# Performance work log

Measured on AMD Instinct MI355X. Metric: run time of the kernel, lower is better.

The kernel has to match this reference:

```python
"""Hybrid decoder trunk: 2 layers of Hymba-style parallel head groups with an
mLSTM matrix-memory group (xLSTM) and a short gated convolution group (LFM2),
each followed by a dense SwiGLU FFN. 16 learned meta tokens are prepended
before layer 1 and dropped after the final RMSNorm.

Inputs : x (BATCH, SEQ, D_MODEL) float32 plus per-layer parameters (leading DEPTH axis).
Output : (BATCH, SEQ, D_MODEL)
"""
import jax, jax.numpy as jnp
from jax import lax
import numpy as np

D_MODEL = 2048
BATCH = 8
SEQ = 2048
DEPTH = 2

N_META = 16
MLSTM_W = D_MODEL // 2
CONV_W = D_MODEL - MLSTM_W
MLSTM_HEADS = 4
DV = MLSTM_W // MLSTM_HEADS
DQK = DV // 2
QK_W = MLSTM_HEADS * DQK
CHUNK = 64
CONV_K = 3
D_FF = -(-8 * D_MODEL // (3 * 256)) * 256
GATE_CAP = 15.0
EPS = 1e-6
SPLIT_SIZES = (QK_W, QK_W, MLSTM_W, MLSTM_W, MLSTM_HEADS, MLSTM_HEADS, CONV_W, CONV_W, CONV_W)
D_IN = sum(SPLIT_SIZES)


def rmsnorm(x, w):
    xf = x.astype(jnp.float32)
    y = xf * lax.rsqrt(jnp.mean(xf * xf, axis=-1, keepdims=True) + EPS)
    return (y * w.astype(jnp.float32)).astype(x.dtype)


def mlstm_chunkwise(q, k, v, log_i, log_f):
    """Stabilised chunkwise-parallel mLSTM.
    q, k: [B,H,T,DQK]; v: [B,H,T,DV]; log_i, log_f: [B,H,T]; T multiple of CHUNK.
    Returns h_tilde = (C_t q_t) / max(|n_t . q_t|, 1)  [B,H,T,DV]."""
    b_, h_, t_, _ = q.shape
    nc = t_ // CHUNK

    def to_chunks(a):
        return jnp.moveaxis(a.reshape(a.shape[:2] + (nc, CHUNK) + a.shape[3:]), 2, 0)

    causal = jnp.tril(jnp.ones((CHUNK, CHUNK), dtype=bool))

    def step(carry, inp):
        c_st, n_st, m_st = carry
        qb, kb, vb, li, lf = inp
        b = jnp.cumsum(lf, axis=-1)
        dmat = jnp.where(causal, b[..., :, None] - b[..., None, :] + li[..., None, :], -jnp.inf)
        inter = b + m_st[..., None]
        m_t = jnp.maximum(inter, jnp.max(dmat, axis=-1))
        w_inter = jnp.exp(inter - m_t)
        s_w = jnp.einsum('bhtd,bhsd->bhts', qb, kb) * jnp.exp(dmat - m_t[..., None])
        num = (w_inter[..., None] * jnp.einsum('bhtd,bhde->bhte', qb, c_st)
               + jnp.einsum('bhts,bhse->bhte', s_w, vb))
        den = w_inter * jnp.einsum('bhtd,bhd->bht', qb, n_st) + jnp.sum(s_w, axis=-1)
        h = num / jnp.maximum(jnp.abs(den), jnp.exp(-m_t))[..., None]
        b_end = b[..., -1]
        decay = b_end[..., None] - b + li
        m_new = jnp.maximum(b_end + m_st, jnp.max(decay, axis=-1))
        w_old = jnp.exp(b_end + m_st - m_new)
        w_in = jnp.exp(decay - m_new[..., None])
        c_new = w_old[..., None, None] * c_st + jnp.einsum('bhs,bhsd,bhse->bhde', w_in, kb, vb)
        n_new = w_old[..., None] * n_st + jnp.einsum('bhs,bhsd->bhd', w_in, kb)
        return (c_new, n_new, m_new), h

    init = (jnp.zeros((b_, h_, q.shape[-1], v.shape[-1]), jnp.float32),
            jnp.zeros((b_, h_, q.shape[-1]), jnp.float32),
            jnp.zeros((b_, h_), jnp.float32))
    _, hs = lax.scan(step, init, tuple(map(to_chunks, (q, k, v, log_i, log_f))))
    return jnp.moveaxis(hs, 0, 2).reshape(b_, h_, t_, v.shape[-1])


def mlstm_group(q, k, v, i_raw, f_raw):
    """q,k: [B,L,H,DQK]; v: [B,L,H,DV]; i_raw,f_raw: [B,L,H]. Meta tokens form a
    leading partial chunk: inert positions are prepended so real frames start on a
    chunk boundary."""
    seq_len = q.shape[1]
    pad_front = (-N_META) % CHUNK
    pad_back = (-(pad_front + seq_len)) % CHUNK
    tr = lambda a: jnp.moveaxis(a.astype(jnp.float32), 1, 2)
    q, k, v = tr(q) * (DQK ** -0.5), tr(k), tr(v)
    log_i = tr(GATE_CAP * jnp.tanh(i_raw.astype(jnp.float32) / GATE_CAP))
    log_f = jax.nn.log_sigmoid(tr(GATE_CAP * jnp.tanh(f_raw.astype(jnp.float32) / GATE_CAP)))
    pad4 = ((0, 0), (0, 0), (pad_front, pad_back), (0, 0))
    pad3 = ((0, 0), (0, 0), (pad_front, pad_back))
    q, k, v = jnp.pad(q, pad4), jnp.pad(k, pad4), jnp.pad(v, pad4)
    log_i = jnp.pad(log_i, pad3, constant_values=-jnp.inf)
    log_f = jnp.pad(log_f, pad3)
    h = mlstm_chunkwise(q, k, v, log_i, log_f)
    return h[:, :, pad_front:pad_front + seq_len]


def short_conv_group(u, gate_b, gate_c, conv_w):
    """y = B * causal_depthwise_conv3(C * u); u, gates: [B,L,CONV_W]; conv_w: [CONV_K, CONV_W]."""
    a = gate_c * u
    seq_len = a.shape[1]
    ap = jnp.pad(a, ((0, 0), (CONV_K - 1, 0), (0, 0)))
    conv = sum(ap[:, j:j + seq_len] * conv_w[j] for j in range(CONV_K))
    return gate_b * conv


def setup_inputs(seed: int = 0) -> dict:
    key = jax.random.key(seed)
    ks = jax.random.split(key, 14)
    nrm = lambda k, shape, s: jax.random.normal(k, shape, jnp.float32) * s
    gain = lambda k, shape: 1.0 + 0.02 * jax.random.normal(k, shape, jnp.float32)
    b_i = nrm(ks[4], (DEPTH, MLSTM_HEADS), 0.1)
    b_f = 3.0 + nrm(ks[5], (DEPTH, MLSTM_HEADS), 0.5)
    return {
        "x": nrm(ks[0], (BATCH, SEQ, D_MODEL), 1.0),
        "meta_tokens": nrm(ks[1], (N_META, D_MODEL), 1.0),
        "norm_mix_w": gain(ks[2], (DEPTH, D_MODEL)),
        "w_in": nrm(ks[3], (DEPTH, D_MODEL, D_IN), D_MODEL ** -0.5),
        "b_gates": jnp.concatenate([b_i, b_f], axis=-1),
        "conv_w": nrm(ks[6], (DEPTH, CONV_K, CONV_W), CONV_K ** -0.5),
        "mlstm_norm_w": gain(ks[7], (DEPTH, MLSTM_W)),
        "w_out": nrm(ks[8], (DEPTH, D_MODEL, D_MODEL), D_MODEL ** -0.5),
        "norm_ffn_w": gain(ks[9], (DEPTH, D_MODEL)),
        "w_gate": nrm(ks[10], (DEPTH, D_MODEL, D_FF), D_MODEL ** -0.5),
        "w_up": nrm(ks[11], (DEPTH, D_MODEL, D_FF), D_MODEL ** -0.5),
        "w_down": nrm(ks[12], (DEPTH, D_FF, D_MODEL), D_FF ** -0.5),
        "norm_final_w": gain(ks[13], (D_MODEL,)),
    }


def reference(x, meta_tokens, norm_mix_w, w_in, b_gates, conv_w, mlstm_norm_w, w_out,
              norm_ffn_w, w_gate, w_up, w_down, norm_final_w):
    bsz = x.shape[0]
    meta = jnp.broadcast_to(meta_tokens.astype(x.dtype)[None], (bsz, N_META, D_MODEL))
    h = jnp.concatenate([meta, x], axis=1)
    seq_len = h.shape[1]
    split_points = np.cumsum(SPLIT_SIZES)[:-1].tolist()
    for l in range(DEPTH):
        hn = rmsnorm(h, norm_mix_w[l])
        proj = hn @ w_in[l]
        q, k, v, og, ig, fg, u, gb, gc = jnp.split(proj, split_points, axis=-1)
        ig = ig + b_gates[l, :MLSTM_HEADS]
        fg = fg + b_gates[l, MLSTM_HEADS:]
        hm = mlstm_group(q.reshape(bsz, seq_len, MLSTM_HEADS, DQK),
                         k.reshape(bsz, seq_len, MLSTM_HEADS, DQK),
                         v.reshape(bsz, seq_len, MLSTM_HEADS, DV), ig, fg)
        hm = rmsnorm(hm, mlstm_norm_w[l].reshape(MLSTM_HEADS, 1, DV))
        hm = jnp.moveaxis(hm, 1, 2).reshape(bsz, seq_len, MLSTM_W).astype(h.dtype)
        hm = jax.nn.sigmoid(og) * hm
        hc = short_conv_group(u, gb, gc, conv_w[l])
        h = h + jnp.concatenate([hm, hc], axis=-1) @ w_out[l]
        hf = rmsnorm(h, norm_ffn_w[l])
        h = h + (jax.nn.silu(hf @ w_gate[l]) * (hf @ w_up[l])) @ w_down[l]
    out = rmsnorm(h, norm_final_w)
    return out[:, N_META:]
```

## Files before the change

### kernel.hip

```cpp
#include <hip/hip_runtime.h>
#include <hip/hip_cooperative_groups.h>
#include <cstdio>
#include <cstdint>
namespace cg = cooperative_groups;
namespace pg8 {
#define PG8_LAS __attribute__((address_space(3)))
typedef unsigned short bf16_t;
typedef short bf16x8 __attribute__((ext_vector_type(8)));
typedef float f32x4 __attribute__((ext_vector_type(4)));
typedef unsigned u32x4 __attribute__((ext_vector_type(4)));
constexpr int BM = 256, BK = 64, HALF = 128, HTB = HALF * BK * 2  , STAGE_BYTES = 8 * HTB, NXCD = 8, WGM = 8;

__host__ __device__ __forceinline__ int lds_byte(int r, int c) { const int st = (r >> 4) * 2 + (c >> 5), rr = r & 15, cc = c & 31, ob = rr * 64 + cc * 2; return st * 1024 + (ob ^ (((ob >> 9) & 1) << 5)); }
__host__ __device__ __forceinline__ void stage_rc(int b, int& R, int& C) { const int st = b / 1024, sb = b % 1024, swz = sb ^ (((sb >> 9) & 1) << 5); R = (st >> 1) * 16 + swz / 64; C = (st & 1) * 32 + (swz % 64) / 2; }
__host__ __device__ __forceinline__ int perm32(int rho) { const int n = rho >> 4, i = rho & 15; return 8 * (i >> 2) + 4 * n + (i & 3); }

struct Unit { int pm, pn; };
struct Gemm { const bf16_t* A; const bf16_t* Bt; int M, N, K; };

struct StaticOrder {
    int nM, nN, nwg, G, c;
    __host__ __device__ void init(int M, int N, int G_, int c_) { nM = M / BM; nN = N / BM; nwg = nM * nN; G = G_; c = c_; }
    __host__ __device__ bool next(int i, Unit& u) const {
        const long L = (long)i * G + c; if (L >= nwg) return false;
        int wgid = (int)L; { const int q = nwg / NXCD, r = nwg % NXCD, xcd = wgid % NXCD, off = wgid / NXCD; wgid = (xcd < r ? xcd * (q + 1) : r * (q + 1) + (xcd - r) * q) + off; }
        const int nig = WGM * nN, gid = wgid / nig, fm = gid * WGM, gsz = (nM - fm) < WGM ? (nM - fm) : WGM;
        u.pm = fm + ((wgid % nig) % gsz); u.pn = (wgid % nig) / gsz; return true;
    }
    __device__ __forceinline__ void a_ready(const Unit&) const {}
    __device__ __forceinline__ void done(const Unit&) const {}
};
__device__ __forceinline__ unsigned cvt_pk_bf16(float lo, float hi) { unsigned r; asm volatile("v_cvt_pk_bf16_f32 %0, %1, %2" : "=v"(r) : "v"(lo), "v"(hi)); return r; }
typedef float f32x2 __attribute__((ext_vector_type(2)));
template <class Epi, class Sched, bool ALIGN_EPI = false, bool SP2 = false>
__device__ __forceinline__ void gemm_phase(PG8_LAS unsigned char* lds, const Gemm g, const Sched& S, const Epi& E, const int wave_in) {
    int tid_; asm volatile("v_mbcnt_lo_u32_b32 %0, -1, 0\n\tv_mbcnt_hi_u32_b32 %0, -1, %0" : "=v"(tid_)); tid_ += wave_in * 64;
    const int tid = tid_, wid = __builtin_amdgcn_readfirstlane(tid >> 6), lane = tid & 63, wr = wid >> 2, wc = wid & 3, fr = lane & 15, fq = lane >> 4;
    const int K = g.K, nt = K / BK;
    unsigned voffA[2], voffB[2];
#pragma unroll
    for (int i = 0; i < 2; ++i) { int R, C; stage_rc(tid * 16 + i * 8192, R, C); const int Rb = Epi::PERM ? ((R & ~31) + perm32(R & 31)) : R;
        voffA[i] = (unsigned)(R * K + C) * 2u; voffB[i] = (unsigned)(Rb * K + C) * 2u; }
    const size_t kstep = (size_t)(BK * 2);
    const size_t hstep = (size_t)HALF * K * 2;
    const size_t tstep = 2 * hstep;
    const unsigned ldsw = (unsigned)wid * 1024u;
    const int aoff = lds_byte(wr * 64 + fr, fq * 8), boff = lds_byte(wc * 32 + fr, fq * 8);
#define PG8_SA(b, h) (((b) * 2 + (h)) * HTB)
#define PG8_SB(b, h) ((4 + (b) * 2 + (h)) * HTB)
#define PG8_STAGE(bufoff, gbase, voff) do { _Pragma("unroll") for (int _i = 0; _i < 2; ++_i) \
        __builtin_amdgcn_global_load_lds((const unsigned*)((const char*)(gbase) + (voff)[_i]), (PG8_LAS unsigned*)(lds + (bufoff) + ldsw + _i * 8192), 16, 0, 0); } while (0)
#define PG8_LDA(dst, b, h) do { _Pragma("unroll") for (int m = 0; m < 4; ++m) _Pragma("unroll") for (int k = 0; k < 2; ++k) dst[m][k] = *(const PG8_LAS bf16x8*)(lds + PG8_SA(b, h) + aoff + m * 2048 + k * 1024); } while (0)
#define PG8_LDB(dst, b, h) do { _Pragma("unroll") for (int n = 0; n < 2; ++n) _Pragma("unroll") for (int k = 0; k < 2; ++k) dst[n][k] = *(const PG8_LAS bf16x8*)(lds + PG8_SB(b, h) + boff + n * 2048 + k * 1024); } while (0)
#define PG8_MMA(ai, bj, At, Bt) do { __builtin_amdgcn_s_setprio(1); _Pragma("unroll") for (int m = 0; m < 4; ++m) _Pragma("unroll") for (int n = 0; n < 2; ++n) _Pragma("unroll") for (int k = 0; k < 2; ++k) \
        acc[ai][bj][m][n] = __builtin_amdgcn_mfma_f32_16x16x32_bf16(Bt[n][k], At[m][k], acc[ai][bj][m][n], 0, 0, 0); __builtin_amdgcn_s_setprio(0); } while (0)
#define PG8_WAIT_V(n) asm volatile("s_waitcnt vmcnt(" #n ")" ::: "memory")
#define PG8_WAIT_L(n) asm volatile("s_waitcnt lgkmcnt(" #n ")" ::: "memory")
#define PG8_BAR __builtin_amdgcn_s_barrier()
#define PG8_SCHED __builtin_amdgcn_sched_barrier(0)
    Unit cur, nxt; int ui = 0;
    if (!S.next(0, cur)) return;
    f32x4 acc[2][2][4][2];
#pragma unroll
    for (int a = 0; a < 2; ++a)
#pragma unroll
        for (int b = 0; b < 2; ++b)
#pragma unroll
            for (int m = 0; m < 4; ++m)
#pragma unroll
                for (int n = 0; n < 2; ++n) acc[a][b][m][n] = (f32x4){0.f, 0.f, 0.f, 0.f};
    bf16x8 At[4][2], B0[2][2], B1[2][2];
    const char* cA = (const char*)g.A + (size_t)cur.pm * tstep; const char* cB = (const char*)g.Bt + (size_t)cur.pn * tstep;
    S.a_ready(cur);
    if constexpr (SP2) {
        PG8_STAGE(PG8_SB(0, 0), cB, voffB); PG8_STAGE(PG8_SB(0, 1), cB + hstep, voffB); PG8_STAGE(PG8_SA(0, 0), cA, voffA); PG8_STAGE(PG8_SA(0, 1), cA + hstep, voffA);
        if (wr == 1) PG8_BAR;
        PG8_WAIT_V(2); PG8_BAR;
        PG8_STAGE(PG8_SB(1, 0), cB + kstep, voffB); PG8_STAGE(PG8_SA(1, 0), cA + kstep, voffA); PG8_STAGE(PG8_SB(1, 1), cB + hstep + kstep, voffB);
        PG8_WAIT_V(6); PG8_BAR;
    } else {
        PG8_STAGE(PG8_SB(0, 0), cB, voffB); PG8_STAGE(PG8_SA(0, 0), cA, voffA); PG8_STAGE(PG8_SB(0, 1), cB + hstep, voffB); PG8_STAGE(PG8_SA(0, 1), cA + hstep, voffA);
        if (wr == 1) PG8_BAR;
        PG8_WAIT_V(4); PG8_BAR;
        PG8_STAGE(PG8_SB(1, 0), cB + kstep, voffB); PG8_STAGE(PG8_SA(1, 0), cA + kstep, voffA); PG8_STAGE(PG8_SB(1, 1), cB + hstep + kstep, voffB);
        PG8_WAIT_V(6); PG8_BAR;
    }
    for (;;) {
        const bool has_next = S.next(ui + 1, nxt);
        const char* nA = has_next ? (const char*)g.A + (size_t)nxt.pm * tstep : cA; const char* nB = has_next ? (const char*)g.Bt + (size_t)nxt.pn * tstep : cB;
        for (int t = 0; t < nt; t += 2) {
            const bool last = (t == nt - 2);
            const char* a1 = cA + (size_t)(t + 1) * kstep;
            const char* a2 = last ? nA : cA + (size_t)(t + 2) * kstep; const char* b2 = last ? nB : cB + (size_t)(t + 2) * kstep;
            const char* a3 = a2 + kstep; const char* b3 = b2 + kstep;
            if (last && has_next) S.a_ready(nxt);
            if constexpr (SP2) {
            PG8_LDB(B0, 0, 0); PG8_LDB(B1, 0, 1); PG8_SCHED; PG8_LDA(At, 0, 0); PG8_STAGE(PG8_SA(1, 1), a1 + hstep, voffA);
            PG8_WAIT_V(8); PG8_WAIT_L(0); PG8_BAR; PG8_MMA(0, 0, At, B0); PG8_MMA(0, 1, At, B1); PG8_BAR; PG8_SCHED;
            PG8_LDA(At, 0, 1); PG8_STAGE(PG8_SB(0, 0), b2, voffB); PG8_STAGE(PG8_SB(0, 1), b2 + hstep, voffB); PG8_STAGE(PG8_SA(0, 0), a2, voffA);
            PG8_WAIT_V(8); PG8_WAIT_L(0); PG8_BAR; PG8_MMA(1, 0, At, B0); PG8_MMA(1, 1, At, B1); PG8_BAR; PG8_SCHED;
            PG8_LDB(B0, 1, 0); PG8_LDB(B1, 1, 1); PG8_SCHED; PG8_LDA(At, 1, 0); PG8_STAGE(PG8_SA(0, 1), a2 + hstep, voffA);
            PG8_WAIT_V(8); PG8_WAIT_L(0); PG8_BAR; PG8_MMA(0, 0, At, B0); PG8_MMA(0, 1, At, B1); PG8_BAR; PG8_SCHED;
            PG8_LDA(At, 1, 1); PG8_STAGE(PG8_SB(1, 0), b3, voffB); PG8_STAGE(PG8_SB(1, 1), b3 + hstep, voffB); PG8_STAGE(PG8_SA(1, 0), a3, voffA);
            PG8_WAIT_V(8); PG8_WAIT_L(0); PG8_BAR; PG8_MMA(1, 0, At, B0); PG8_MMA(1, 1, At, B1); PG8_BAR; PG8_SCHED;
            } else {
            PG8_LDB(B0, 0, 0); PG8_SCHED; PG8_LDA(At, 0, 0); PG8_STAGE(PG8_SA(1, 1), a1 + hstep, voffA);
            PG8_WAIT_L(8); PG8_BAR; PG8_WAIT_L(0); PG8_MMA(0, 0, At, B0); PG8_BAR; PG8_SCHED;
            PG8_LDB(B1, 0, 1); PG8_STAGE(PG8_SB(0, 0), b2, voffB);
            PG8_BAR; PG8_WAIT_L(0); PG8_MMA(0, 1, At, B1); PG8_BAR;
            PG8_LDA(At, 0, 1); PG8_STAGE(PG8_SA(0, 0), a2, voffA);
            PG8_BAR; PG8_WAIT_L(0); PG8_MMA(1, 0, At, B0); PG8_BAR; PG8_SCHED;
            PG8_STAGE(PG8_SB(0, 1), b2 + hstep, voffB);
            PG8_WAIT_V(6); PG8_BAR; PG8_MMA(1, 1, At, B1); PG8_BAR;
            PG8_LDB(B0, 1, 0); PG8_SCHED; PG8_LDA(At, 1, 0); PG8_STAGE(PG8_SA(0, 1), a2 + hstep, voffA);
            PG8_WAIT_L(8); PG8_BAR; PG8_WAIT_L(0); PG8_MMA(0, 0, At, B0); PG8_BAR; PG8_SCHED;
            PG8_LDB(B1, 1, 1); PG8_STAGE(PG8_SB(1, 0), b3, voffB);
            PG8_BAR; PG8_WAIT_L(0); PG8_MMA(0, 1, At, B1); PG8_BAR;
            PG8_LDA(At, 1, 1); PG8_STAGE(PG8_SA(1, 0), a3, voffA);
            PG8_BAR; PG8_WAIT_L(0); PG8_MMA(1, 0, At, B0); PG8_BAR; PG8_SCHED;
            PG8_STAGE(PG8_SB(1, 1), b3 + hstep, voffB);
            PG8_WAIT_V(6); PG8_BAR; PG8_MMA(1, 1, At, B1); PG8_BAR;
            }
        }
        if constexpr (ALIGN_EPI) { if (wr == 0) PG8_BAR; }
        if constexpr (!Epi::AFTER_DRAIN) { E(acc, cur, wr, wc, fr, fq); S.done(cur); }
        if (!has_next) break;
#pragma unroll
        for (int a = 0; a < 2; ++a)
#pragma unroll
            for (int b = 0; b < 2; ++b)
#pragma unroll
                for (int m = 0; m < 4; ++m)
#pragma unroll
                    for (int n = 0; n < 2; ++n) acc[a][b][m][n] = (f32x4){0.f, 0.f, 0.f, 0.f};
        cur = nxt; cA = nA; cB = nB; ++ui;
        if constexpr (ALIGN_EPI) { if (wr == 1) PG8_BAR; }
    }
    PG8_WAIT_V(0);
    if constexpr (!ALIGN_EPI) { if (wr == 0) PG8_BAR; }
    PG8_BAR;
    if constexpr (Epi::AFTER_DRAIN) { E.fused(acc, cur, wr, wc, fr, fq, lds, wid, lane); S.done(cur); }
#undef PG8_SA
#undef PG8_SB
#undef PG8_STAGE
#undef PG8_LDA
#undef PG8_LDB
#undef PG8_MMA
#undef PG8_WAIT_V
#undef PG8_WAIT_L
#undef PG8_BAR
#undef PG8_SCHED
}
}

#define LAS __attribute__((address_space(3)))
typedef unsigned short bf16_t;
typedef short bf16x8 __attribute__((ext_vector_type(8)));
typedef short s16x4 __attribute__((ext_vector_type(4)));
typedef float f32x4 __attribute__((ext_vector_type(4)));
typedef unsigned u32x4 __attribute__((ext_vector_type(4)));
typedef unsigned u32x2 __attribute__((ext_vector_type(2)));

constexpr int D = 2048, NB = 8, SEQ = 2048, NMETA = 16, NHEAD = 4, DV = 256, DQK = 128;
constexpr int MREAL = NB * SEQ;
constexpr int MMETA = NB * NMETA;
constexpr int MTOT = MREAL + MMETA;
constexpr int MPAD = 16640;
constexpr int DIN = 6152, NPROJ = 6144, DFF = 5632, NGU = 2 * DFF;
constexpr int C_Q = 0, C_K = 512, C_V = 1024, C_OG = 2048, C_U = 3072, C_GB = 4096, C_GC = 5120;
constexpr float EPS = 1e-6f, GATE_CAP = 15.0f;
constexpr int NCHUNK = 33;

constexpr size_t MiB = 1u << 20;
constexpr size_t SZ_WT_IN = (size_t)NPROJ * D * 2, SZ_WT_OUT = (size_t)D * D * 2, SZ_WT_GU = (size_t)NGU * D * 2, SZ_WT_DN = (size_t)D * DFF * 2;
constexpr size_t WS_WT_IN = 0, WS_WT_OUT = 48 * MiB, WS_WT_GU = 64 * MiB, WS_WT_DN = 152 * MiB;
constexpr size_t WS_XA = 196 * MiB;
constexpr size_t WS_PROJ = 261 * MiB;
constexpr size_t WS_NUM = 456 * MiB;
constexpr size_t WS_HMETA = 489 * MiB;
constexpr size_t WS_LI = 491 * MiB, WS_LF = WS_LI + MiB / 2, WS_DEN = 492 * MiB, WS_MT = WS_DEN + MiB / 2;
constexpr size_t WS_CTL = 493 * MiB, CTL_BYTES = 65536;
constexpr size_t WS_END = 494 * MiB;
static_assert(2 * SZ_WT_IN <= WS_WT_OUT - WS_WT_IN && 2 * SZ_WT_OUT <= WS_WT_GU - WS_WT_OUT && 2 * SZ_WT_GU <= WS_WT_DN - WS_WT_GU && 2 * SZ_WT_DN <= WS_XA - WS_WT_DN, "ws map");
static_assert((size_t)MPAD * D * 2 <= WS_PROJ - WS_XA && (size_t)MPAD * NPROJ * 2 <= WS_NUM - WS_PROJ && (size_t)MPAD * 1024 * 2 <= WS_HMETA - WS_NUM, "ws map");

constexpr int LDS_BYTES = 147456;
constexpr int NWAVES = 8, NTHREADS = 512;

__device__ __forceinline__ unsigned cvt_pk(float lo, float hi) { unsigned r; asm volatile("v_cvt_pk_bf16_f32 %0, %1, %2" : "=v"(r) : "v"(lo), "v"(hi)); return r; }
__device__ __forceinline__ float bf2f(unsigned short b) { return __uint_as_float(((unsigned)b) << 16); }
__device__ __forceinline__ float bflo(unsigned w) { return __uint_as_float(w << 16); }
__device__ __forceinline__ float bfhi(unsigned w) { return __uint_as_float(w & 0xffff0000u); }
__device__ __forceinline__ float wave_sum(float v) {
#pragma unroll
    for (int o = 1; o < 64; o <<= 1) v += __shfl_xor(v, o);
    return v;
}
__device__ __forceinline__ float wave_max(float v) {
#pragma unroll
    for (int o = 1; o < 64; o <<= 1) v = fmaxf(v, __shfl_xor(v, o));
    return v;
}

struct Args {
    const float *x, *meta, *nmw, *win, *bg, *cw, *mnw, *wout, *nfw, *wg, *wu, *wd, *nfin;
    float* out; unsigned char* ws; int ph_lo, ph_hi;
};
static_assert(sizeof(Args) == 15 * 8 + 8, "Args has no padding");

__device__ __forceinline__ float* hrow(const Args& a, int m) { return m < MREAL ? a.out + (size_t)m * D : (float*)(a.ws + WS_HMETA) + (size_t)(m - MREAL) * D; }

struct EpiProj {
    static constexpr bool PERM = true, AFTER_DRAIN = false;
    bf16_t* O;
    __device__ __forceinline__ void operator()(const f32x4 (&acc)[2][2][4][2], const pg8::Unit& u, int wr, int wc, int fr, int fq) const {
        const int row0 = u.pm * 256 + wr * 64 + fr, colt = u.pn * 256;
        const float sc = (colt < C_K) ? 0.08838834764831845f : 1.0f;
        const int col0 = colt + wc * 32 + 8 * fq;
#pragma unroll
        for (int ai = 0; ai < 2; ++ai)
#pragma unroll
            for (int m = 0; m < 4; ++m) { bf16_t* rowp = O + (size_t)(row0 + ai * 128 + m * 16) * NPROJ + col0;
#pragma unroll
                for (int bj = 0; bj < 2; ++bj) { const f32x4 v0 = acc[ai][bj][m][0] * sc, v1 = acc[ai][bj][m][1] * sc;
                    u32x4 w; w.x = cvt_pk(v0[0], v0[1]); w.y = cvt_pk(v0[2], v0[3]); w.z = cvt_pk(v1[0], v1[1]); w.w = cvt_pk(v1[2], v1[3]);
                    *(u32x4*)(rowp + bj * 128) = w; } }
    }
};
struct EpiResid {
    static constexpr bool PERM = false, AFTER_DRAIN = false;
    float* out; float* hmeta;
    __device__ __forceinline__ void operator()(const f32x4 (&acc)[2][2][4][2], const pg8::Unit& u, int wr, int wc, int fr, int fq) const {
        float* hb = (u.pm < MREAL / 256) ? out + (size_t)u.pm * 256 * D : hmeta;
        const int r0 = wr * 64 + fr, col0 = u.pn * 256 + wc * 32 + 4 * fq;
#pragma unroll
        for (int ai = 0; ai < 2; ++ai)
#pragma unroll
            for (int m = 0; m < 4; ++m) { float* rowp = hb + (size_t)(r0 + ai * 128 + m * 16) * D + col0;
                f32x4 old[2][2];
#pragma unroll
                for (int bj = 0; bj < 2; ++bj)
#pragma unroll
                    for (int n = 0; n < 2; ++n) old[bj][n] = *(const f32x4*)(rowp + bj * 128 + n * 16);
#pragma unroll
                for (int bj = 0; bj < 2; ++bj)
#pragma unroll
                    for (int n = 0; n < 2; ++n) *(f32x4*)(rowp + bj * 128 + n * 16) = old[bj][n] + acc[ai][bj][m][n];
            }
    }
};
struct EpiSwiglu {
    static constexpr bool PERM = true, AFTER_DRAIN = false;
    bf16_t* O;
    __device__ __forceinline__ void operator()(const f32x4 (&acc)[2][2][4][2], const pg8::Unit& u, int wr, int wc, int fr, int fq) const {
        const int row0 = u.pm * 256 + wr * 64 + fr, col0 = u.pn * 128 + wc * 32 + 8 * fq;
#pragma unroll
        for (int ai = 0; ai < 2; ++ai)
#pragma unroll
            for (int m = 0; m < 4; ++m) { bf16_t* rowp = O + (size_t)(row0 + ai * 128 + m * 16) * DFF + col0;
                float r[8];
#pragma unroll
                for (int n = 0; n < 2; ++n)
#pragma unroll
                    for (int j = 0; j < 4; ++j) { const float g = acc[ai][0][m][n][j], up = acc[ai][1][m][n][j]; r[n * 4 + j] = g * up * __builtin_amdgcn_rcpf(1.0f + __expf(-g)); }
                u32x4 w; w.x = cvt_pk(r[0], r[1]); w.y = cvt_pk(r[2], r[3]); w.z = cvt_pk(r[4], r[5]); w.w = cvt_pk(r[6], r[7]);
                *(u32x4*)rowp = w; }
    }
};

#define RLX_AGENT __ATOMIC_RELAXED, __HIP_MEMORY_SCOPE_AGENT
#define XB_TMO      128
#define XB_XCNT(j)  (256  + 64 * (j))
#define XB_XSUB(j)  (1280 + 64 * (j))
#define XB_XGEN(j)  (2304 + 64 * (j))
#define XB_TOP      3328
#define XB_TOPGEN   3392
#define XCD_BAR_WORDS 3456
#define XB_SPIN_CAP (1u << 18)

__device__ __forceinline__ unsigned xb_ld(unsigned* p)              { return __hip_atomic_load(p, __ATOMIC_RELAXED, __HIP_MEMORY_SCOPE_AGENT); }
__device__ __forceinline__ unsigned xb_add(unsigned* p, unsigned v) { return __hip_atomic_fetch_add(p, v, __ATOMIC_RELAXED, __HIP_MEMORY_SCOPE_AGENT); }
__device__ __forceinline__ unsigned xb_xcc_id() { return (unsigned)__builtin_amdgcn_s_getreg((3 << 11) | 20) & 0xFu; }
#define XB_SPIN(cond, bar) do { unsigned _sp = 0; while (cond) { __builtin_amdgcn_s_sleep(1); \
    if ((++_sp & 255u) == 0u) { if (xb_ld(&(bar)[XB_TMO])) break; if (_sp > XB_SPIN_CAP) { atomicAdd(&(bar)[XB_TMO], 1u); break; } } } } while (0)

struct XcdBarrier {
    unsigned* bar; unsigned x;
    volatile LAS unsigned* st;
};

__device__ __forceinline__ XcdBarrier xcd_barrier_post(unsigned* bar, volatile LAS unsigned* st) {
    XcdBarrier b; b.bar = bar; b.x = xb_xcc_id(); b.st = st;
    if (threadIdx.x == 0) (void)xb_add(&bar[XB_XCNT(b.x)], 1u);
    return b;
}
__device__ __forceinline__ void xcd_barrier_complete(unsigned* bar, unsigned x, unsigned& nloc, unsigned& nx) {
    const unsigned G = gridDim.x * gridDim.y * gridDim.z;
    unsigned sum, cnt, mine, sp = 0u;
    for (;;) {
        sum = 0u; cnt = 0u; mine = 0u;
#pragma unroll
        for (unsigned j = 0; j < 16; ++j) { const unsigned c = xb_ld(&bar[XB_XCNT(j)]); sum += c; cnt += (c > 0u) ? 1u : 0u; mine = (j == x) ? c : mine; }
        if (sum == G) break;
        __builtin_amdgcn_s_sleep(1);
        if ((++sp & 255u) == 0u) { if (xb_ld(&bar[XB_TMO])) break; if (sp > XB_SPIN_CAP) { atomicAdd(&bar[XB_TMO], 1u); break; } }
    }
    nloc = mine > 0u ? mine : 1u; nx = cnt > 0u ? cnt : 1u;
}

__device__ __forceinline__ void xcd_barrier(const XcdBarrier& b) {
    asm volatile("s_waitcnt vmcnt(0)" ::: "memory");
    __syncthreads();
    if (threadIdx.x == 0) {
        unsigned* bar = b.bar;
        __builtin_amdgcn_s_waitcnt(0);
        unsigned nloc = b.st[0], nx = b.st[1];
        if (nloc == 0u) { xcd_barrier_complete(bar, b.x, nloc, nx); b.st[0] = nloc; b.st[1] = nx; }
        const unsigned old = xb_add(&bar[XB_XSUB(b.x)], 1u);
        const unsigned gen = old / nloc;
        if (old + 1u == (gen + 1u) * nloc) {
            __builtin_amdgcn_fence(__ATOMIC_RELEASE, "agent");
            asm volatile("s_waitcnt vmcnt(0)" ::: "memory");
            const unsigned og = xb_add(&bar[XB_TOP], 1u);
            const unsigned tg = og / nx;
            if (og + 1u == (tg + 1u) * nx) xb_add(&bar[XB_TOPGEN], 1u);
            else XB_SPIN(xb_ld(&bar[XB_TOPGEN]) == tg, bar);
            __builtin_amdgcn_fence(__ATOMIC_ACQUIRE, "agent");
            xb_add(&bar[XB_XGEN(b.x)], 1u);
            asm volatile("s_waitcnt vmcnt(0)" ::: "memory");
        } else {
            XB_SPIN(xb_ld(&bar[XB_XGEN(b.x)]) == gen, bar);
            __builtin_amdgcn_fence(__ATOMIC_ACQUIRE, "agent");
            asm volatile("s_waitcnt vmcnt(0)" ::: "memory");
        }
    }
    __syncthreads();
}


__device__ __forceinline__ void tr_item(const float* W, int ldw, int k0, int src_n0, bf16_t* WT, int K, int dst_row0, LAS float* scr, int lane) {
#pragma unroll 8
    for (int i = 0; i < 32; ++i) { const int kk = 2 * i + (lane >> 5); scr[kk * 33 + (lane & 31)] = W[(size_t)(k0 + kk) * ldw + src_n0 + (lane & 31)]; }
    asm volatile("s_waitcnt lgkmcnt(0)" ::: "memory");
    const int c = lane & 7;
#pragma unroll
    for (int j = 0; j < 4; ++j) { const int n = (lane >> 3) + 8 * j; const LAS float* s = scr + (8 * c) * 33 + n;
        u32x4 o; o.x = cvt_pk(s[0 * 33], s[1 * 33]); o.y = cvt_pk(s[2 * 33], s[3 * 33]); o.z = cvt_pk(s[4 * 33], s[5 * 33]); o.w = cvt_pk(s[6 * 33], s[7 * 33]);
        *(u32x4*)(WT + (size_t)(dst_row0 + n) * K + k0 + 8 * c) = o; }
    asm volatile("s_waitcnt lgkmcnt(0)" ::: "memory");
}
__device__ __forceinline__ void weights_phase(const Args& a, LAS unsigned char* lds, int wave, int lane) {
    LAS float* scr = (LAS float*)(lds + wave * 16384);
    const int gw = blockIdx.x * NWAVES + wave, NGW = gridDim.x * NWAVES;
    constexpr int I_IN = 32 * 192, I_OUT = 32 * 64, I_G = 32 * 176, I_DN = 88 * 64, I_LAYER = I_IN + I_OUT + 2 * I_G + I_DN;
    for (int it = gw; it < 2 * I_LAYER; it += NGW) {
        const int l = it / I_LAYER; int r = it - l * I_LAYER;
        if (r < I_IN) { const int kb = r / 192, nb = r % 192, d0 = nb * 32; tr_item(a.win + (size_t)l * D * DIN, DIN, kb * 64, d0 + (d0 >= 3072 ? 8 : 0), (bf16_t*)(a.ws + WS_WT_IN + l * SZ_WT_IN), D, d0, scr, lane); continue; } r -= I_IN;
        if (r < I_OUT) { const int kb = r / 64, nb = r % 64; tr_item(a.wout + (size_t)l * D * D, D, kb * 64, nb * 32, (bf16_t*)(a.ws + WS_WT_OUT + l * SZ_WT_OUT), D, nb * 32, scr, lane); continue; } r -= I_OUT;
        if (r < I_G) { const int kb = r / 176, nb = r % 176, n0 = nb * 32; tr_item(a.wg + (size_t)l * D * DFF, DFF, kb * 64, n0, (bf16_t*)(a.ws + WS_WT_GU + l * SZ_WT_GU), D, (n0 >> 7) * 256 + (n0 & 127), scr, lane); continue; } r -= I_G;
        if (r < I_G) { const int kb = r / 176, nb = r % 176, n0 = nb * 32; tr_item(a.wu + (size_t)l * D * DFF, DFF, kb * 64, n0, (bf16_t*)(a.ws + WS_WT_GU + l * SZ_WT_GU), D, (n0 >> 7) * 256 + 128 + (n0 & 127), scr, lane); continue; } r -= I_G;
        { const int kb = r / 64, nb = r % 64; tr_item(a.wd + (size_t)l * DFF * D, D, kb * 64, nb * 32, (bf16_t*)(a.ws + WS_WT_DN + l * SZ_WT_DN), DFF, nb * 32, scr, lane); }
    }
}

template <int MODE>
__device__ __forceinline__ void norm_phase(const Args& a, int layer, LAS unsigned char* lds, int wave, int lane) {
    const float* nw = MODE <= 1 ? a.nmw + layer * D : (MODE == 2 ? a.nfw + layer * D : a.nfin);
    LAS float* WG = (LAS float*)lds;
    if (MODE <= 1) {
        const float* wsrc = a.win + (size_t)layer * D * DIN + 3072;
        for (int k = wave * 64 + lane; k < D; k += NTHREADS) { const f32x4 g0 = *(const f32x4*)(wsrc + (size_t)k * DIN), g1 = *(const f32x4*)(wsrc + (size_t)k * DIN + 4);
            WG[0 * D + k] = g0[0]; WG[1 * D + k] = g0[1]; WG[2 * D + k] = g0[2]; WG[3 * D + k] = g0[3]; WG[4 * D + k] = g1[0]; WG[5 * D + k] = g1[1]; WG[6 * D + k] = g1[2]; WG[7 * D + k] = g1[3]; }
        __syncthreads();
    }
    bf16_t* XA = (bf16_t*)(a.ws + WS_XA); float* LI = (float*)(a.ws + WS_LI); float* LF = (float*)(a.ws + WS_LF);
    const int gw = blockIdx.x * NWAVES + wave, NGW = gridDim.x * NWAVES;
    f32x4 w[8];
#pragma unroll
    for (int j = 0; j < 8; ++j) w[j] = *((const f32x4*)nw + lane + 64 * j);
    for (int m = gw; m < (MODE == 3 ? MREAL : MTOT); m += NGW) {
        const float* src = MODE == 0 ? (m < MREAL ? a.x + (size_t)m * D : a.meta + (size_t)((m - MREAL) & 15) * D) : hrow(a, m);
        f32x4 v[8]; float ss = 0.f;
#pragma unroll
        for (int j = 0; j < 8; ++j) { v[j] = *((const f32x4*)src + lane + 64 * j); ss += (v[j][0] * v[j][0] + v[j][1] * v[j][1]) + (v[j][2] * v[j][2] + v[j][3] * v[j][3]); }
        if (MODE == 0) { float* hp = hrow(a, m);
#pragma unroll
            for (int j = 0; j < 8; ++j) *((f32x4*)hp + lane + 64 * j) = v[j]; }
        const float rstd = rsqrtf(wave_sum(ss) * (1.0f / D) + EPS);
#pragma unroll
        for (int j = 0; j < 8; ++j) v[j] = v[j] * rstd * w[j];
        if (MODE == 3) { float* op = a.out + (size_t)m * D;
#pragma unroll
            for (int j = 0; j < 8; ++j) *((f32x4*)op + lane + 64 * j) = v[j];
        } else { bf16_t* op = XA + (size_t)m * D;
#pragma unroll
            for (int j = 0; j < 8; ++j) { u32x2 o; o.x = cvt_pk(v[j][0], v[j][1]); o.y = cvt_pk(v[j][2], v[j][3]); *((u32x2*)op + lane + 64 * j) = o; } }
        if (MODE <= 1) {
            float mine = 0.f;
#pragma unroll
            for (int g = 0; g < 8; ++g) { float s = 0.f;
#pragma unroll
                for (int j = 0; j < 8; ++j) { const f32x4 wg = *((const LAS f32x4*)(WG + g * D) + lane + 64 * j); s += (v[j][0] * wg[0] + v[j][1] * wg[1]) + (v[j][2] * wg[2] + v[j][3] * wg[3]); }
                s = wave_sum(s); mine = (lane == g) ? s : mine; }
            if (lane < 8) { const float raw = mine + a.bg[layer * 8 + lane]; const float e2 = __expf(raw * (2.0f / GATE_CAP)); const float cp = GATE_CAP * (e2 - 1.0f) / (e2 + 1.0f);
                if (lane < 4) LI[m * 4 + lane] = cp; else LF[m * 4 + lane - 4] = fminf(cp, 0.f) - __logf(1.0f + __expf(-fabsf(cp))); }
        }
    }
}

__device__ __forceinline__ bf16x8 pack8(const f32x4& x, const f32x4& y) {
    u32x4 w; w.x = cvt_pk(x[0], x[1]); w.y = cvt_pk(x[2], x[3]); w.z = cvt_pk(y[0], y[1]); w.w = cvt_pk(y[2], y[3]); return __builtin_bit_cast(bf16x8, w);
}
typedef short v4i16_t __attribute__((ext_vector_type(4)));
__device__ __forceinline__ s16x4 lds_tr(LAS unsigned char* p) { return __builtin_bit_cast(s16x4, __builtin_amdgcn_ds_read_tr16_b64_v4i16((LAS v4i16_t*)p)); }
#define MFMA16(x, y, c) __builtin_amdgcn_mfma_f32_16x16x32_bf16((x), (y), (c), 0, 0, 0)
constexpr int KIMG_STRIDE = 288, KIMG_BYTES = 64 * KIMG_STRIDE, MWAVE_BYTES = KIMG_BYTES + 1024;
constexpr int MLSTM_WAVES = 4;

__device__ __forceinline__ void mlstm_item(const Args& a, int bh, int sl, LAS unsigned char* kimg, int lane) {
    const bf16_t* proj = (const bf16_t*)(a.ws + WS_PROJ);
    const float* LI = (const float*)(a.ws + WS_LI); const float* LF = (const float*)(a.ws + WS_LF);
    bf16_t* NUM = (bf16_t*)(a.ws + WS_NUM); float* DEN = (float*)(a.ws + WS_DEN); float* MT = (float*)(a.ws + WS_MT);
    LAS float* sc = (LAS float*)(kimg + KIMG_BYTES);
    const int b = bh >> 2, hd = bh & 3, fr = lane & 15, fq = lane >> 4;
    const bool den_item = (sl == 16);
    const int vcol = C_V + hd * 256 + (den_item ? 0 : sl * 16) + fr;
    f32x4 C[8];
#pragma unroll
    for (int i = 0; i < 8; ++i) C[i] = (f32x4){0.f, 0.f, 0.f, 0.f};
    float m_st = 0.f;
#pragma unroll 1
    for (int c = 0; c < NCHUNK; ++c) {
#define ROWOF(p) (c == 0 ? (MREAL + b * 16 + ((p) < 48 ? 0 : (p) - 48)) : (b * SEQ + (c - 1) * 64 + (p)))
        float w_old, m_new;
        {
            const int rl = ROWOF(lane);
            float lf = LF[rl * 4 + hd], li = LI[rl * 4 + hd];
            if (c == 0 && lane < 48) { lf = 0.f; li = -1e30f; }
            float bc = lf;
#pragma unroll
            for (int o = 1; o < 64; o <<= 1) { const float t = __shfl_up(bc, o); bc += (lane >= o) ? t : 0.f; }
            const float b_end = __shfl(bc, 63);
            const float decay = b_end - bc + li;
            m_new = fmaxf(b_end + m_st, wave_max(decay));
            w_old = __expf(b_end + m_st - m_new);
            sc[lane] = li - bc; sc[64 + lane] = __expf(decay - m_new); sc[128 + lane] = bc;
        }
#pragma unroll
        for (int xb = 0; xb < 4; ++xb) { const bf16_t* rp = proj + (size_t)ROWOF(xb * 16 + fr) * NPROJ + C_K + hd * 128 + fq * 4; LAS unsigned char* wp = kimg + (xb * 16 + fr) * KIMG_STRIDE + fq * 8;
#pragma unroll
            for (int kc = 0; kc < 4; ++kc) { const s16x4 lo = *(const s16x4*)(rp + 32 * kc), hi = *(const s16x4*)(rp + 32 * kc + 16); *(LAS s16x4*)(wp + 64 * kc) = lo; *(LAS s16x4*)(wp + 64 * kc + 32) = hi; } }
        asm volatile("s_waitcnt lgkmcnt(0)" ::: "memory");
        bf16x8 vf[2], wvf[2];
#pragma unroll
        for (int ks = 0; ks < 2; ++ks) { float vv[8];
#pragma unroll
            for (int h = 0; h < 2; ++h) { const f32x4 wi = *(const LAS f32x4*)(sc + 64 + 32 * ks + 16 * h + 4 * fq);
#pragma unroll
                for (int q = 0; q < 4; ++q) { const int s = 32 * ks + 16 * h + 4 * fq + q;
                    const unsigned short raw = den_item ? (unsigned short)(fr == 0 ? 0x3F80 : 0) : proj[(size_t)ROWOF(s) * NPROJ + vcol];
                    vf[ks][4 * h + q] = (short)raw; vv[4 * h + q] = bf2f(raw) * wi[q]; } }
            wvf[ks] = pack8((f32x4){vv[0], vv[1], vv[2], vv[3]}, (f32x4){vv[4], vv[5], vv[6], vv[7]}); }
        bf16x8 cf[4];
#pragma unroll
        for (int kc = 0; kc < 4; ++kc) cf[kc] = pack8(C[2 * kc], C[2 * kc + 1]);
#pragma unroll
        for (int tb = 0; tb < 4; ++tb) {
            const int t = tb * 16 + fr;
            bf16x8 qf[4];
            { const bf16_t* rp = proj + (size_t)ROWOF(t) * NPROJ + C_Q + hd * 128 + fq * 4;
#pragma unroll
              for (int kc = 0; kc < 4; ++kc) { const s16x4 lo = *(const s16x4*)(rp + 32 * kc), hi = *(const s16x4*)(rp + 32 * kc + 16); qf[kc] = __builtin_shufflevector(lo, hi, 0, 1, 2, 3, 4, 5, 6, 7); } }
            f32x4 S[4];
#pragma unroll
            for (int sb = 0; sb < 4; ++sb) { f32x4 acc = (f32x4){0.f, 0.f, 0.f, 0.f}; const LAS unsigned char* kp = kimg + (sb * 16 + fr) * KIMG_STRIDE + fq * 8;
#pragma unroll
                for (int kc = 0; kc < 4; ++kc) { const s16x4 lo = *(const LAS s16x4*)(kp + 64 * kc), hi = *(const LAS s16x4*)(kp + 64 * kc + 32);
                    acc = MFMA16(__builtin_shufflevector(lo, hi, 0, 1, 2, 3, 4, 5, 6, 7), qf[kc], acc); }
                S[sb] = acc; }
            const float bt = sc[128 + t];
            f32x4 gs[4];
#pragma unroll
            for (int sb = 0; sb < 4; ++sb) gs[sb] = *(const LAS f32x4*)(sc + sb * 16 + 4 * fq);
            float dmax = -1e30f;
#pragma unroll
            for (int sb = 0; sb < 4; ++sb)
#pragma unroll
                for (int jj = 0; jj < 4; ++jj) { const int s = sb * 16 + fq * 4 + jj; const float d = (s <= t) ? bt + gs[sb][jj] : -1e30f; dmax = fmaxf(dmax, d); }
            dmax = fmaxf(dmax, __shfl_xor(dmax, 16)); dmax = fmaxf(dmax, __shfl_xor(dmax, 32));
            const float inter = bt + m_st, mt = fmaxf(inter, dmax);
            sc[192 + t] = __expf(inter - mt);
#pragma unroll
            for (int sb = 0; sb < 4; ++sb)
#pragma unroll
                for (int jj = 0; jj < 4; ++jj) { const int s = sb * 16 + fq * 4 + jj; const float e = (s <= t) ? __expf(bt + gs[sb][jj] - mt) : 0.f; S[sb][jj] *= e; }
            f32x4 nm = (f32x4){0.f, 0.f, 0.f, 0.f};
#pragma unroll
            for (int kc = 0; kc < 4; ++kc) nm = MFMA16(qf[kc], cf[kc], nm);
            nm = nm * *(const LAS f32x4*)(sc + 192 + tb * 16 + 4 * fq);
#pragma unroll
            for (int ks = 0; ks < 2; ++ks) nm = MFMA16(pack8(S[2 * ks], S[2 * ks + 1]), vf[ks], nm);
#pragma unroll
            for (int jj = 0; jj < 4; ++jj) { const int tt = tb * 16 + fq * 4 + jj;
                if (c > 0 || tt >= 48) { const int row = ROWOF(tt);
                    if (!den_item) NUM[(size_t)row * 1024 + hd * 256 + sl * 16 + fr] = (bf16_t)(cvt_pk(nm[jj], 0.f) & 0xffffu);
                    else if (fr == 0) DEN[row * 4 + hd] = nm[jj]; } }
            if (den_item && fq == 0 && (c > 0 || t >= 48)) MT[ROWOF(t) * 4 + hd] = mt;
        }
#pragma unroll
        for (int dt = 0; dt < 8; ++dt) { f32x4 cc = C[dt] * w_old;
#pragma unroll
            for (int ks = 0; ks < 2; ++ks) { LAS unsigned char* tp = kimg + (32 * ks + 4 * fq + (fr >> 2)) * KIMG_STRIDE + (dt * 16 + 4 * (fr & 3)) * 2;
                const s16x4 lo = lds_tr(tp), hi = lds_tr(tp + 16 * KIMG_STRIDE);
                cc = MFMA16(__builtin_shufflevector(lo, hi, 0, 1, 2, 3, 4, 5, 6, 7), wvf[ks], cc); }
            C[dt] = cc; }
        m_st = m_new;
        asm volatile("s_waitcnt lgkmcnt(0)" ::: "memory");
#undef ROWOF
    }
}
__device__ __forceinline__ void mlstm_phase(const Args& a, LAS unsigned char* lds, int wave, int lane) {
    if (wave >= MLSTM_WAVES) return;
    LAS unsigned char* kimg = lds + wave * MWAVE_BYTES;
    for (int it = wave * (int)gridDim.x + (int)blockIdx.x; it < 32 * 17; it += MLSTM_WAVES * (int)gridDim.x) mlstm_item(a, it / 17, it % 17, kimg, lane);
}

__device__ __forceinline__ void cat_phase(const Args& a, int layer, int wave, int lane) {
    const bf16_t* proj = (const bf16_t*)(a.ws + WS_PROJ); const bf16_t* NUM = (const bf16_t*)(a.ws + WS_NUM);
    const float* DEN = (const float*)(a.ws + WS_DEN); const float* MT = (const float*)(a.ws + WS_MT);
    bf16_t* XA = (bf16_t*)(a.ws + WS_XA);
    const float* mnw = a.mnw + layer * 1024; const float* cw = a.cw + layer * 3 * 1024;
    const int gw = blockIdx.x * NWAVES + wave, NGW = gridDim.x * NWAVES;
    for (int m = gw; m < MTOT; m += NGW) {
        int p1, p2;
        if (m < MREAL) { const int t = m & (SEQ - 1), b = m >> 11; p1 = t >= 1 ? m - 1 : MREAL + b * 16 + 15; p2 = t >= 2 ? m - 2 : MREAL + b * 16 + 14 + t; }
        else { const int j = (m - MREAL) & 15; p1 = j >= 1 ? m - 1 : -1; p2 = j >= 2 ? m - 2 : -1; }
        const bf16_t* pr = proj + (size_t)m * NPROJ; const bf16_t* pr1 = proj + (size_t)(p1 < 0 ? m : p1) * NPROJ; const bf16_t* pr2 = proj + (size_t)(p2 < 0 ? m : p2) * NPROJ;
        const float z1 = p1 < 0 ? 0.f : 1.f, z2 = p2 < 0 ? 0.f : 1.f;
#pragma unroll
        for (int j = 0; j < 4; ++j) {
            const int c = lane * 4 + 256 * j;
            const u32x2 nv = *(const u32x2*)(NUM + (size_t)m * 1024 + c);
            const float den = DEN[m * 4 + j], mt = MT[m * 4 + j];
            const float sc = 1.0f / fmaxf(fabsf(den), __expf(-mt));
            float h0 = bflo(nv.x) * sc, h1 = bfhi(nv.x) * sc, h2 = bflo(nv.y) * sc, h3 = bfhi(nv.y) * sc;
            const float r = rsqrtf(wave_sum((h0 * h0 + h1 * h1) + (h2 * h2 + h3 * h3)) * (1.0f / DV) + EPS);
            const f32x4 w4 = *(const f32x4*)(mnw + c);
            const u32x2 ogv = *(const u32x2*)(pr + C_OG + c);
            const float s0 = 1.0f / (1.0f + __expf(-bflo(ogv.x))), s1 = 1.0f / (1.0f + __expf(-bfhi(ogv.x))), s2 = 1.0f / (1.0f + __expf(-bflo(ogv.y))), s3 = 1.0f / (1.0f + __expf(-bfhi(ogv.y)));
            u32x2 o; o.x = cvt_pk(s0 * h0 * r * w4[0], s1 * h1 * r * w4[1]); o.y = cvt_pk(s2 * h2 * r * w4[2], s3 * h3 * r * w4[3]);
            *(u32x2*)(XA + (size_t)m * D + c) = o;
            const u32x2 u0 = *(const u32x2*)(pr + C_U + c), g0 = *(const u32x2*)(pr + C_GC + c), gb = *(const u32x2*)(pr + C_GB + c);
            const u32x2 u1 = *(const u32x2*)(pr1 + C_U + c), g1 = *(const u32x2*)(pr1 + C_GC + c), u2 = *(const u32x2*)(pr2 + C_U + c), g2 = *(const u32x2*)(pr2 + C_GC + c);
            const f32x4 k0 = *(const f32x4*)(cw + c), k1 = *(const f32x4*)(cw + 1024 + c), k2 = *(const f32x4*)(cw + 2048 + c);
            float cv[4];
            cv[0] = z2 * bflo(u2.x) * bflo(g2.x) * k0[0] + z1 * bflo(u1.x) * bflo(g1.x) * k1[0] + bflo(u0.x) * bflo(g0.x) * k2[0];
            cv[1] = z2 * bfhi(u2.x) * bfhi(g2.x) * k0[1] + z1 * bfhi(u1.x) * bfhi(g1.x) * k1[1] + bfhi(u0.x) * bfhi(g0.x) * k2[1];
            cv[2] = z2 * bflo(u2.y) * bflo(g2.y) * k0[2] + z1 * bflo(u1.y) * bflo(g1.y) * k1[2] + bflo(u0.y) * bflo(g0.y) * k2[2];
            cv[3] = z2 * bfhi(u2.y) * bfhi(g2.y) * k0[3] + z1 * bfhi(u1.y) * bfhi(g1.y) * k1[3] + bfhi(u0.y) * bfhi(g0.y) * k2[3];
            u32x2 oc; oc.x = cvt_pk(bflo(gb.x) * cv[0], bfhi(gb.x) * cv[1]); oc.y = cvt_pk(bflo(gb.y) * cv[2], bfhi(gb.y) * cv[3]);
            *(u32x2*)(XA + (size_t)m * D + 1024 + c) = oc;
        }
    }
}

#ifndef MK_PER_PHASE
#define MK_PER_PHASE 0
#endif

__device__ __forceinline__ Args launder(const Args& s) { Args r = s;
    asm volatile("" : "+s"(r.x), "+s"(r.meta), "+s"(r.nmw), "+s"(r.win), "+s"(r.bg), "+s"(r.cw), "+s"(r.mnw), "+s"(r.wout), "+s"(r.nfw), "+s"(r.wg), "+s"(r.wu), "+s"(r.wd), "+s"(r.nfin), "+s"(r.out), "+s"(r.ws));
    return r; }
constexpr int N_PHASES = 17;

__global__ void __launch_bounds__(NTHREADS, 2) hymba_fwd(Args a_in) {
    extern __shared__ __attribute__((aligned(16))) unsigned char lds_raw[];
    LAS unsigned char* lds = (LAS unsigned char*)lds_raw;
    const int wave = __builtin_amdgcn_readfirstlane(threadIdx.x >> 6);
#define LANE() ({ int l_; asm volatile("v_mbcnt_lo_u32_b32 %0, -1, 0\n\tv_mbcnt_hi_u32_b32 %0, -1, %0" : "=v"(l_)); l_; })
    const int G = gridDim.x, bid = blockIdx.x;
    const int lo = a_in.ph_lo, hi = a_in.ph_hi;
    volatile LAS unsigned* MISC = (volatile LAS unsigned*)(lds + 131072);
    XcdBarrier bar; bar.bar = (unsigned*)(a_in.ws + WS_CTL); bar.x = 0; bar.st = MISC + 8;
    if (hi - lo > 1) { if (threadIdx.x < 64) MISC[threadIdx.x] = 0u; __syncthreads(); bar = xcd_barrier_post((unsigned*)(a_in.ws + WS_CTL), MISC + 8); }
#define IN(k) (lo <= (k) && (k) < hi)
#ifndef PROBE
#define PROBE 0
#endif
#define DUP(n) for (int rep_ = 0; rep_ < ((PROBE == (n)) ? 2 : 1); ++rep_)
#define SEAM(k) do { if (IN(k) && IN((k) + 1)) { if ((k) == 0) cg::this_grid().sync(); else xcd_barrier(bar); if (PROBE == 9) xcd_barrier(bar); } } while (0)
    if (IN(0)) { const Args a = launder(a_in); DUP(1) { weights_phase(a, lds, wave, LANE()); __syncthreads(); } norm_phase<0>(a, 0, lds, wave, LANE()); __syncthreads(); }
    SEAM(0);
#pragma unroll
    for (int l = 0; l < 2; ++l) {
        const int p0 = 1 + 8 * l;
        if (IN(p0 + 0)) DUP(2) { const Args a = launder(a_in); pg8::Gemm g{(const bf16_t*)(a.ws + WS_XA), (const bf16_t*)(a.ws + WS_WT_IN + l * SZ_WT_IN), MPAD, NPROJ, D}; pg8::StaticOrder S; S.init(MPAD, NPROJ, G, bid);
            EpiProj E{(bf16_t*)(a.ws + WS_PROJ)}; pg8::gemm_phase<EpiProj, pg8::StaticOrder, true, true>(lds, g, S, E, wave); }
        SEAM(p0 + 0);
        if (IN(p0 + 1)) DUP(3) { const Args a = launder(a_in); mlstm_phase(a, lds, wave, LANE()); __syncthreads(); }
        SEAM(p0 + 1);
        if (IN(p0 + 2)) DUP(4) { const Args a = launder(a_in); cat_phase(a, l, wave, LANE()); }
        SEAM(p0 + 2);
        if (IN(p0 + 3)) { const Args a = launder(a_in); pg8::Gemm g{(const bf16_t*)(a.ws + WS_XA), (const bf16_t*)(a.ws + WS_WT_OUT + l * SZ_WT_OUT), MPAD, D, D}; pg8::StaticOrder S; S.init(MPAD, D, G, bid);
            EpiResid E{a.out, (float*)(a.ws + WS_HMETA)}; pg8::gemm_phase<EpiResid, pg8::StaticOrder, true, true>(lds, g, S, E, wave); }
        SEAM(p0 + 3);
        if (IN(p0 + 4)) DUP(5) { const Args a = launder(a_in); norm_phase<2>(a, l, lds, wave, LANE()); }
        SEAM(p0 + 4);
        if (IN(p0 + 5)) DUP(6) { const Args a = launder(a_in); pg8::Gemm g{(const bf16_t*)(a.ws + WS_XA), (const bf16_t*)(a.ws + WS_WT_GU + l * SZ_WT_GU), MPAD, NGU, D}; pg8::StaticOrder S; S.init(MPAD, NGU, G, bid);
            EpiSwiglu E{(bf16_t*)(a.ws + WS_PROJ)}; pg8::gemm_phase<EpiSwiglu, pg8::StaticOrder, true, true>(lds, g, S, E, wave); }
        SEAM(p0 + 5);
        if (IN(p0 + 6)) { const Args a = launder(a_in); pg8::Gemm g{(const bf16_t*)(a.ws + WS_PROJ), (const bf16_t*)(a.ws + WS_WT_DN + l * SZ_WT_DN), MPAD, D, DFF}; pg8::StaticOrder S; S.init(MPAD, D, G, bid);
            EpiResid E{a.out, (float*)(a.ws + WS_HMETA)}; pg8::gemm_phase<EpiResid, pg8::StaticOrder, true, true>(lds, g, S, E, wave); }
        SEAM(p0 + 6);
        if (IN(p0 + 7)) { const Args a = launder(a_in); if (l == 0) { norm_phase<1>(a, 1, lds, wave, LANE()); __syncthreads(); } else norm_phase<3>(a, 0, lds, wave, LANE()); }
        if (l == 0) SEAM(p0 + 7);
    }
#undef IN
#undef SEAM
}

extern "C" void kernel_launch(void* const* d_in, const int* in_sizes, int n_in, void* d_out, int out_size, void* d_ws, size_t ws_size, hipStream_t stream) {
    static int grid = 0;
    if (grid == 0) {
        if (n_in != 13 || in_sizes[0] != MREAL * D || out_size != MREAL * D || ws_size < WS_END) {
            fprintf(stderr, "kernel_launch: unexpected shapes (n_in %d, in0 %d, out %d, ws %zu; need ws >= %zu); nothing launched\n", n_in, n_in > 0 ? in_sizes[0] : -1, out_size, ws_size, (size_t)WS_END); grid = -1; return; }
        int dev = 0, cus = 0, per_cu = 0;
        hipGetDevice(&dev); hipDeviceGetAttribute(&cus, hipDeviceAttributeMultiprocessorCount, dev);
        if (hipFuncSetAttribute((const void*)hymba_fwd, hipFuncAttributeMaxDynamicSharedMemorySize, LDS_BYTES) != hipSuccess) { fprintf(stderr, "kernel_launch: hipFuncSetAttribute failed\n"); grid = -1; return; }
        if (hipOccupancyMaxActiveBlocksPerMultiprocessor(&per_cu, (const void*)hymba_fwd, NTHREADS, LDS_BYTES) != hipSuccess || per_cu < 1) { fprintf(stderr, "kernel_launch: occupancy query says %d\n", per_cu); per_cu = 1; }
        (void)hipGetLastError();
        grid = cus * per_cu;
    }
    if (grid < 0) return;
    Args a{};
    a.x = (const float*)d_in[0]; a.meta = (const float*)d_in[1]; a.nmw = (const float*)d_in[2]; a.win = (const float*)d_in[3]; a.bg = (const float*)d_in[4]; a.cw = (const float*)d_in[5];
    a.mnw = (const float*)d_in[6]; a.wout = (const float*)d_in[7]; a.nfw = (const float*)d_in[8]; a.wg = (const float*)d_in[9]; a.wu = (const float*)d_in[10]; a.wd = (const float*)d_in[11]; a.nfin = (const float*)d_in[12];
    a.out = (float*)d_out; a.ws = (unsigned char*)d_ws;
#if MK_PER_PHASE
    for (int p = 0; p < N_PHASES; ++p) { a.ph_lo = p; a.ph_hi = p + 1; hipLaunchKernelGGL(hymba_fwd, dim3(grid), dim3(NTHREADS), LDS_BYTES, stream, a); }
#else
    a.ph_lo = 0; a.ph_hi = N_PHASES;
    if (hipMemsetAsync((char*)d_ws + WS_CTL, 0, CTL_BYTES, stream) != hipSuccess) { fprintf(stderr, "kernel_launch: memset failed\n"); return; }
    void* args[] = {&a};
    hipError_t e = hipLaunchCooperativeKernel((const void*)hymba_fwd, dim3(grid), dim3(NTHREADS), args, LDS_BYTES, stream);
    if (e != hipSuccess) fprintf(stderr, "kernel_launch: cooperative launch failed: %s (grid %d)\n", hipGetErrorString(e), grid);
#endif
}
```

Before: 4.889 ms.

## Double-buffer mLSTM K chunks via direct-to-LDS DMA and global address-space pointers

```diff
diff --git a/kernel.hip b/kernel.hip
--- a/kernel.hip
+++ b/kernel.hip
@@ -208,11 +208,16 @@
 };
 static_assert(sizeof(Args) == 15 * 8 + 8, "Args has no padding");
 
-__device__ __forceinline__ float* hrow(const Args& a, int m) { return m < MREAL ? a.out + (size_t)m * D : (float*)(a.ws + WS_HMETA) + (size_t)(m - MREAL) * D; }
+#define GAS __attribute__((address_space(1)))
+struct PArgs {
+    const GAS float *x, *meta, *nmw, *win, *bg, *cw, *mnw, *wout, *nfw, *wg, *wu, *wd, *nfin;
+    GAS float* out; GAS unsigned char* ws;
+};
+__device__ __forceinline__ GAS float* hrow(const PArgs& a, int m) { return m < MREAL ? a.out + (size_t)m * D : (GAS float*)(a.ws + WS_HMETA) + (size_t)(m - MREAL) * D; }
 
 struct EpiProj {
     static constexpr bool PERM = true, AFTER_DRAIN = false;
-    bf16_t* O;
+    GAS bf16_t* O;
     __device__ __forceinline__ void operator()(const f32x4 (&acc)[2][2][4][2], const pg8::Unit& u, int wr, int wc, int fr, int fq) const {
         const int row0 = u.pm * 256 + wr * 64 + fr, colt = u.pn * 256;
         const float sc = (colt < C_K) ? 0.08838834764831845f : 1.0f;
@@ -220,51 +225,51 @@
 #pragma unroll
         for (int ai = 0; ai < 2; ++ai)
 #pragma unroll
-            for (int m = 0; m < 4; ++m) { bf16_t* rowp = O + (size_t)(row0 + ai * 128 + m * 16) * NPROJ + col0;
+            for (int m = 0; m < 4; ++m) { GAS bf16_t* rowp = O + (size_t)(row0 + ai * 128 + m * 16) * NPROJ + col0;
 #pragma unroll
                 for (int bj = 0; bj < 2; ++bj) { const f32x4 v0 = acc[ai][bj][m][0] * sc, v1 = acc[ai][bj][m][1] * sc;
                     u32x4 w; w.x = cvt_pk(v0[0], v0[1]); w.y = cvt_pk(v0[2], v0[3]); w.z = cvt_pk(v1[0], v1[1]); w.w = cvt_pk(v1[2], v1[3]);
-                    *(u32x4*)(rowp + bj * 128) = w; } }
+                    *(GAS u32x4*)(rowp + bj * 128) = w; } }
     }
 };
 struct EpiResid {
     static constexpr bool PERM = false, AFTER_DRAIN = false;
-    float* out; float* hmeta;
+    GAS float* out; GAS float* hmeta;
     __device__ __forceinline__ void operator()(const f32x4 (&acc)[2][2][4][2], const pg8::Unit& u, int wr, int wc, int fr, int fq) const {
-        float* hb = (u.pm < MREAL / 256) ? out + (size_t)u.pm * 256 * D : hmeta;
+        GAS float* hb = (u.pm < MREAL / 256) ? out + (size_t)u.pm * 256 * D : hmeta;
         const int r0 = wr * 64 + fr, col0 = u.pn * 256 + wc * 32 + 4 * fq;
 #pragma unroll
         for (int ai = 0; ai < 2; ++ai)
 #pragma unroll
-            for (int m = 0; m < 4; ++m) { float* rowp = hb + (size_t)(r0 + ai * 128 + m * 16) * D + col0;
+            for (int m = 0; m < 4; ++m) { GAS float* rowp = hb + (size_t)(r0 + ai * 128 + m * 16) * D + col0;
                 f32x4 old[2][2];
 #pragma unroll
                 for (int bj = 0; bj < 2; ++bj)
 #pragma unroll
-                    for (int n = 0; n < 2; ++n) old[bj][n] = *(const f32x4*)(rowp + bj * 128 + n * 16);
+                    for (int n = 0; n < 2; ++n) old[bj][n] = *(const GAS f32x4*)(rowp + bj * 128 + n * 16);
 #pragma unroll
                 for (int bj = 0; bj < 2; ++bj)
 #pragma unroll
-                    for (int n = 0; n < 2; ++n) *(f32x4*)(rowp + bj * 128 + n * 16) = old[bj][n] + acc[ai][bj][m][n];
+                    for (int n = 0; n < 2; ++n) *(GAS f32x4*)(rowp + bj * 128 + n * 16) = old[bj][n] + acc[ai][bj][m][n];
             }
     }
 };
 struct EpiSwiglu {
     static constexpr bool PERM = true, AFTER_DRAIN = false;
-    bf16_t* O;
+    GAS bf16_t* O;
     __device__ __forceinline__ void operator()(const f32x4 (&acc)[2][2][4][2], const pg8::Unit& u, int wr, int wc, int fr, int fq) const {
         const int row0 = u.pm * 256 + wr * 64 + fr, col0 = u.pn * 128 + wc * 32 + 8 * fq;
 #pragma unroll
         for (int ai = 0; ai < 2; ++ai)
 #pragma unroll
-            for (int m = 0; m < 4; ++m) { bf16_t* rowp = O + (size_t)(row0 + ai * 128 + m * 16) * DFF + col0;
+            for (int m = 0; m < 4; ++m) { GAS bf16_t* rowp = O + (size_t)(row0 + ai * 128 + m * 16) * DFF + col0;
                 float r[8];
 #pragma unroll
                 for (int n = 0; n < 2; ++n)
 #pragma unroll
                     for (int j = 0; j < 4; ++j) { const float g = acc[ai][0][m][n][j], up = acc[ai][1][m][n][j]; r[n * 4 + j] = g * up * __builtin_amdgcn_rcpf(1.0f + __expf(-g)); }
                 u32x4 w; w.x = cvt_pk(r[0], r[1]); w.y = cvt_pk(r[2], r[3]); w.z = cvt_pk(r[4], r[5]); w.w = cvt_pk(r[6], r[7]);
-                *(u32x4*)rowp = w; }
+                *(GAS u32x4*)rowp = w; }
     }
 };
 
@@ -338,7 +343,7 @@
 }
 
 
-__device__ __forceinline__ void tr_item(const float* W, int ldw, int k0, int src_n0, bf16_t* WT, int K, int dst_row0, LAS float* scr, int lane) {
+__device__ __forceinline__ void tr_item(const GAS float* W, int ldw, int k0, int src_n0, GAS bf16_t* WT, int K, int dst_row0, LAS float* scr, int lane) {
 #pragma unroll 8
     for (int i = 0; i < 32; ++i) { const int kk = 2 * i + (lane >> 5); scr[kk * 33 + (lane & 31)] = W[(size_t)(k0 + kk) * ldw + src_n0 + (lane & 31)]; }
     asm volatile("s_waitcnt lgkmcnt(0)" ::: "memory");
@@ -346,55 +351,55 @@
 #pragma unroll
     for (int j = 0; j < 4; ++j) { const int n = (lane >> 3) + 8 * j; const LAS float* s = scr + (8 * c) * 33 + n;
         u32x4 o; o.x = cvt_pk(s[0 * 33], s[1 * 33]); o.y = cvt_pk(s[2 * 33], s[3 * 33]); o.z = cvt_pk(s[4 * 33], s[5 * 33]); o.w = cvt_pk(s[6 * 33], s[7 * 33]);
-        *(u32x4*)(WT + (size_t)(dst_row0 + n) * K + k0 + 8 * c) = o; }
+        *(GAS u32x4*)(WT + (size_t)(dst_row0 + n) * K + k0 + 8 * c) = o; }
     asm volatile("s_waitcnt lgkmcnt(0)" ::: "memory");
 }
-__device__ __forceinline__ void weights_phase(const Args& a, LAS unsigned char* lds, int wave, int lane) {
+__device__ __forceinline__ void weights_phase(const PArgs& a, LAS unsigned char* lds, int wave, int lane) {
     LAS float* scr = (LAS float*)(lds + wave * 16384);
     const int gw = blockIdx.x * NWAVES + wave, NGW = gridDim.x * NWAVES;
     constexpr int I_IN = 32 * 192, I_OUT = 32 * 64, I_G = 32 * 176, I_DN = 88 * 64, I_LAYER = I_IN + I_OUT + 2 * I_G + I_DN;
     for (int it = gw; it < 2 * I_LAYER; it += NGW) {
         const int l = it / I_LAYER; int r = it - l * I_LAYER;
-        if (r < I_IN) { const int kb = r / 192, nb = r % 192, d0 = nb * 32; tr_item(a.win + (size_t)l * D * DIN, DIN, kb * 64, d0 + (d0 >= 3072 ? 8 : 0), (bf16_t*)(a.ws + WS_WT_IN + l * SZ_WT_IN), D, d0, scr, lane); continue; } r -= I_IN;
-        if (r < I_OUT) { const int kb = r / 64, nb = r % 64; tr_item(a.wout + (size_t)l * D * D, D, kb * 64, nb * 32, (bf16_t*)(a.ws + WS_WT_OUT + l * SZ_WT_OUT), D, nb * 32, scr, lane); continue; } r -= I_OUT;
-        if (r < I_G) { const int kb = r / 176, nb = r % 176, n0 = nb * 32; tr_item(a.wg + (size_t)l * D * DFF, DFF, kb * 64, n0, (bf16_t*)(a.ws + WS_WT_GU + l * SZ_WT_GU), D, (n0 >> 7) * 256 + (n0 & 127), scr, lane); continue; } r -= I_G;
-        if (r < I_G) { const int kb = r / 176, nb = r % 176, n0 = nb * 32; tr_item(a.wu + (size_t)l * D * DFF, DFF, kb * 64, n0, (bf16_t*)(a.ws + WS_WT_GU + l * SZ_WT_GU), D, (n0 >> 7) * 256 + 128 + (n0 & 127), scr, lane); continue; } r -= I_G;
-        { const int kb = r / 64, nb = r % 64; tr_item(a.wd + (size_t)l * DFF * D, D, kb * 64, nb * 32, (bf16_t*)(a.ws + WS_WT_DN + l * SZ_WT_DN), DFF, nb * 32, scr, lane); }
+        if (r < I_IN) { const int kb = r / 192, nb = r % 192, d0 = nb * 32; tr_item(a.win + (size_t)l * D * DIN, DIN, kb * 64, d0 + (d0 >= 3072 ? 8 : 0), (GAS bf16_t*)(a.ws + WS_WT_IN + l * SZ_WT_IN), D, d0, scr, lane); continue; } r -= I_IN;
+        if (r < I_OUT) { const int kb = r / 64, nb = r % 64; tr_item(a.wout + (size_t)l * D * D, D, kb * 64, nb * 32, (GAS bf16_t*)(a.ws + WS_WT_OUT + l * SZ_WT_OUT), D, nb * 32, scr, lane); continue; } r -= I_OUT;
+        if (r < I_G) { const int kb = r / 176, nb = r % 176, n0 = nb * 32; tr_item(a.wg + (size_t)l * D * DFF, DFF, kb * 64, n0, (GAS bf16_t*)(a.ws + WS_WT_GU + l * SZ_WT_GU), D, (n0 >> 7) * 256 + (n0 & 127), scr, lane); continue; } r -= I_G;
+        if (r < I_G) { const int kb = r / 176, nb = r % 176, n0 = nb * 32; tr_item(a.wu + (size_t)l * D * DFF, DFF, kb * 64, n0, (GAS bf16_t*)(a.ws + WS_WT_GU + l * SZ_WT_GU), D, (n0 >> 7) * 256 + 128 + (n0 & 127), scr, lane); continue; } r -= I_G;
+        { const int kb = r / 64, nb = r % 64; tr_item(a.wd + (size_t)l * DFF * D, D, kb * 64, nb * 32, (GAS bf16_t*)(a.ws + WS_WT_DN + l * SZ_WT_DN), DFF, nb * 32, scr, lane); }
     }
 }
 
 template <int MODE>
-__device__ __forceinline__ void norm_phase(const Args& a, int layer, LAS unsigned char* lds, int wave, int lane) {
-    const float* nw = MODE <= 1 ? a.nmw + layer * D : (MODE == 2 ? a.nfw + layer * D : a.nfin);
+__device__ __forceinline__ void norm_phase(const PArgs& a, int layer, LAS unsigned char* lds, int wave, int lane) {
+    const GAS float* nw = MODE <= 1 ? a.nmw + layer * D : (MODE == 2 ? a.nfw + layer * D : a.nfin);
     LAS float* WG = (LAS float*)lds;
     if (MODE <= 1) {
-        const float* wsrc = a.win + (size_t)layer * D * DIN + 3072;
-        for (int k = wave * 64 + lane; k < D; k += NTHREADS) { const f32x4 g0 = *(const f32x4*)(wsrc + (size_t)k * DIN), g1 = *(const f32x4*)(wsrc + (size_t)k * DIN + 4);
+        const GAS float* wsrc = a.win + (size_t)layer * D * DIN + 3072;
+        for (int k = wave * 64 + lane; k < D; k += NTHREADS) { const f32x4 g0 = *(const GAS f32x4*)(wsrc + (size_t)k * DIN), g1 = *(const GAS f32x4*)(wsrc + (size_t)k * DIN + 4);
             WG[0 * D + k] = g0[0]; WG[1 * D + k] = g0[1]; WG[2 * D + k] = g0[2]; WG[3 * D + k] = g0[3]; WG[4 * D + k] = g1[0]; WG[5 * D + k] = g1[1]; WG[6 * D + k] = g1[2]; WG[7 * D + k] = g1[3]; }
         __syncthreads();
     }
-    bf16_t* XA = (bf16_t*)(a.ws + WS_XA); float* LI = (float*)(a.ws + WS_LI); float* LF = (float*)(a.ws + WS_LF);
+    GAS bf16_t* XA = (GAS bf16_t*)(a.ws + WS_XA); GAS float* LI = (GAS float*)(a.ws + WS_LI); GAS float* LF = (GAS float*)(a.ws + WS_LF);
     const int gw = blockIdx.x * NWAVES + wave, NGW = gridDim.x * NWAVES;
     f32x4 w[8];
 #pragma unroll
-    for (int j = 0; j < 8; ++j) w[j] = *((const f32x4*)nw + lane + 64 * j);
+    for (int j = 0; j < 8; ++j) w[j] = *((const GAS f32x4*)nw + lane + 64 * j);
     for (int m = gw; m < (MODE == 3 ? MREAL : MTOT); m += NGW) {
-        const float* src = MODE == 0 ? (m < MREAL ? a.x + (size_t)m * D : a.meta + (size_t)((m - MREAL) & 15) * D) : hrow(a, m);
+        const GAS float* src = MODE == 0 ? (m < MREAL ? a.x + (size_t)m * D : a.meta + (size_t)((m - MREAL) & 15) * D) : hrow(a, m);
         f32x4 v[8]; float ss = 0.f;
 #pragma unroll
-        for (int j = 0; j < 8; ++j) { v[j] = *((const f32x4*)src + lane + 64 * j); ss += (v[j][0] * v[j][0] + v[j][1] * v[j][1]) + (v[j][2] * v[j][2] + v[j][3] * v[j][3]); }
-        if (MODE == 0) { float* hp = hrow(a, m);
-#pragma unroll
-            for (int j = 0; j < 8; ++j) *((f32x4*)hp + lane + 64 * j) = v[j]; }
+        for (int j = 0; j < 8; ++j) { v[j] = *((const GAS f32x4*)src + lane + 64 * j); ss += (v[j][0] * v[j][0] + v[j][1] * v[j][1]) + (v[j][2] * v[j][2] + v[j][3] * v[j][3]); }
+        if (MODE == 0) { GAS float* hp = hrow(a, m);
+#pragma unroll
+            for (int j = 0; j < 8; ++j) *((GAS f32x4*)hp + lane + 64 * j) = v[j]; }
         const float rstd = rsqrtf(wave_sum(ss) * (1.0f / D) + EPS);
 #pragma unroll
         for (int j = 0; j < 8; ++j) v[j] = v[j] * rstd * w[j];
-        if (MODE == 3) { float* op = a.out + (size_t)m * D;
-#pragma unroll
-            for (int j = 0; j < 8; ++j) *((f32x4*)op + lane + 64 * j) = v[j];
-        } else { bf16_t* op = XA + (size_t)m * D;
-#pragma unroll
-            for (int j = 0; j < 8; ++j) { u32x2 o; o.x = cvt_pk(v[j][0], v[j][1]); o.y = cvt_pk(v[j][2], v[j][3]); *((u32x2*)op + lane + 64 * j) = o; } }
+        if (MODE == 3) { GAS float* op = a.out + (size_t)m * D;
+#pragma unroll
+            for (int j = 0; j < 8; ++j) *((GAS f32x4*)op + lane + 64 * j) = v[j];
+        } else { GAS bf16_t* op = XA + (size_t)m * D;
+#pragma unroll
+            for (int j = 0; j < 8; ++j) { u32x2 o; o.x = cvt_pk(v[j][0], v[j][1]); o.y = cvt_pk(v[j][2], v[j][3]); *((GAS u32x2*)op + lane + 64 * j) = o; } }
         if (MODE <= 1) {
             float mine = 0.f;
 #pragma unroll
@@ -414,28 +419,44 @@
 typedef short v4i16_t __attribute__((ext_vector_type(4)));
 __device__ __forceinline__ s16x4 lds_tr(LAS unsigned char* p) { return __builtin_bit_cast(s16x4, __builtin_amdgcn_ds_read_tr16_b64_v4i16((LAS v4i16_t*)p)); }
 #define MFMA16(x, y, c) __builtin_amdgcn_mfma_f32_16x16x32_bf16((x), (y), (c), 0, 0, 0)
-constexpr int KIMG_STRIDE = 288, KIMG_BYTES = 64 * KIMG_STRIDE, MWAVE_BYTES = KIMG_BYTES + 1024;
-constexpr int MLSTM_WAVES = 4;
-
-__device__ __forceinline__ void mlstm_item(const Args& a, int bh, int sl, LAS unsigned char* kimg, int lane) {
-    const bf16_t* proj = (const bf16_t*)(a.ws + WS_PROJ);
-    const float* LI = (const float*)(a.ws + WS_LI); const float* LF = (const float*)(a.ws + WS_LF);
-    bf16_t* NUM = (bf16_t*)(a.ws + WS_NUM); float* DEN = (float*)(a.ws + WS_DEN); float* MT = (float*)(a.ws + WS_MT);
-    LAS float* sc = (LAS float*)(kimg + KIMG_BYTES);
-    const int b = bh >> 2, hd = bh & 3, fr = lane & 15, fq = lane >> 4;
+constexpr int KIMG_STRIDE = 288, KIMG_BYTES = 64 * KIMG_STRIDE, MWAVE_BYTES = 2 * KIMG_BYTES + 1024;
+constexpr int MLSTM_WAVES = 3;
+
+__device__ __forceinline__ void mlstm_item(const PArgs& a, int bh, int sl, LAS unsigned char* kbase, int lane_in) {
+    const GAS bf16_t* proj = (const GAS bf16_t*)(a.ws + WS_PROJ);
+    const GAS float* LI = (const GAS float*)(a.ws + WS_LI); const GAS float* LF = (const GAS float*)(a.ws + WS_LF);
+    GAS bf16_t* NUM = (GAS bf16_t*)(a.ws + WS_NUM); GAS float* DEN = (GAS float*)(a.ws + WS_DEN); GAS float* MT = (GAS float*)(a.ws + WS_MT);
+    LAS float* sc = (LAS float*)(kbase + 2 * KIMG_BYTES);
+    const int b = bh >> 2, hd = bh & 3;
     const bool den_item = (sl == 16);
-    const int vcol = C_V + hd * 256 + (den_item ? 0 : sl * 16) + fr;
+    int lane = lane_in; asm volatile("" : "+v"(lane));
+    int fr = lane & 15, fq = lane >> 4;
+    int vcol = C_V + hd * 256 + (den_item ? 0 : sl * 16) + fr;
     f32x4 C[8];
 #pragma unroll
     for (int i = 0; i < 8; ++i) C[i] = (f32x4){0.f, 0.f, 0.f, 0.f};
     float m_st = 0.f;
+#define ROWOF(cc, p) ((cc) == 0 ? (MREAL + b * 16 + ((p) < 48 ? 0 : (p) - 48)) : (b * SEQ + ((cc) - 1) * 64 + (p)))
+    unsigned vpre[8]; float lfpre, lipre; bf16x8 qpre[4];
+#define K_DMA(cc, buf) do { LAS unsigned char* kd_ = kbase + (buf) * KIMG_BYTES; \
+        _Pragma("unroll") for (int j = 0; j < 18; ++j) { const int g_ = j * 64 + lane, row_ = g_ / 18, col_ = g_ - row_ * 18; \
+            const GAS bf16_t* src_ = proj + (size_t)ROWOF(cc, row_) * NPROJ + C_K + hd * 128 + (col_ < 16 ? col_ : 15) * 8; \
+            __builtin_amdgcn_global_load_lds((const GAS unsigned*)src_, (LAS unsigned*)(kd_ + j * 1024), 16, 0, 0); } } while (0)
+#define LOAD_CHUNK(cc) do { \
+        _Pragma("unroll") for (int i = 0; i < 8; ++i) { const int s0_ = 32 * (i >> 2) + 16 * ((i >> 1) & 1) + 4 * fq + 2 * (i & 1); \
+            const unsigned lo_ = den_item ? 0u : (unsigned)proj[(size_t)ROWOF(cc, s0_) * NPROJ + vcol], hi_ = den_item ? 0u : (unsigned)proj[(size_t)ROWOF(cc, s0_ + 1) * NPROJ + vcol]; vpre[i] = lo_ | (hi_ << 16); } \
+        { const int rl_ = ROWOF(cc, lane); lfpre = LF[rl_ * 4 + hd]; lipre = LI[rl_ * 4 + hd]; } } while (0)
+#define LOAD_Q(cc, tb_) do { const GAS bf16_t* rp_ = proj + (size_t)ROWOF(cc, (tb_) * 16 + fr) * NPROJ + C_Q + hd * 128 + fq * 4; \
+        _Pragma("unroll") for (int kc = 0; kc < 4; ++kc) { const s16x4 lo_ = *(const GAS s16x4*)(rp_ + 32 * kc), hi_ = *(const GAS s16x4*)(rp_ + 32 * kc + 16); qpre[kc] = __builtin_shufflevector(lo_, hi_, 0, 1, 2, 3, 4, 5, 6, 7); } } while (0)
+    K_DMA(0, 0); LOAD_CHUNK(0); LOAD_Q(0, 0);
+    asm volatile("s_waitcnt vmcnt(0)" ::: "memory");
 #pragma unroll 1
     for (int c = 0; c < NCHUNK; ++c) {
-#define ROWOF(p) (c == 0 ? (MREAL + b * 16 + ((p) < 48 ? 0 : (p) - 48)) : (b * SEQ + (c - 1) * 64 + (p)))
+        const int cn = c + 1 < NCHUNK ? c + 1 : c;
+        asm volatile("" : "+v"(lane)); fr = lane & 15; fq = lane >> 4; vcol = C_V + hd * 256 + (den_item ? 0 : sl * 16) + fr;
         float w_old, m_new;
         {
-            const int rl = ROWOF(lane);
-            float lf = LF[rl * 4 + hd], li = LI[rl * 4 + hd];
+            float lf = lfpre, li = lipre;
             if (c == 0 && lane < 48) { lf = 0.f; li = -1e30f; }
             float bc = lf;
 #pragma unroll
@@ -446,20 +467,23 @@
             w_old = __expf(b_end + m_st - m_new);
             sc[lane] = li - bc; sc[64 + lane] = __expf(decay - m_new); sc[128 + lane] = bc;
         }
-#pragma unroll
-        for (int xb = 0; xb < 4; ++xb) { const bf16_t* rp = proj + (size_t)ROWOF(xb * 16 + fr) * NPROJ + C_K + hd * 128 + fq * 4; LAS unsigned char* wp = kimg + (xb * 16 + fr) * KIMG_STRIDE + fq * 8;
-#pragma unroll
-            for (int kc = 0; kc < 4; ++kc) { const s16x4 lo = *(const s16x4*)(rp + 32 * kc), hi = *(const s16x4*)(rp + 32 * kc + 16); *(LAS s16x4*)(wp + 64 * kc) = lo; *(LAS s16x4*)(wp + 64 * kc + 32) = hi; } }
+        LAS unsigned char* kimg = kbase + (c & 1) * KIMG_BYTES;
+        K_DMA(cn, (c + 1) & 1);
+        unsigned vraw[8];
+#pragma unroll
+        for (int i = 0; i < 8; ++i) vraw[i] = vpre[i];
         asm volatile("s_waitcnt lgkmcnt(0)" ::: "memory");
+        LOAD_CHUNK(cn);
         bf16x8 vf[2], wvf[2];
 #pragma unroll
-        for (int ks = 0; ks < 2; ++ks) { float vv[8];
+        for (int ks = 0; ks < 2; ++ks) { float vv[8]; u32x4 vw;
 #pragma unroll
             for (int h = 0; h < 2; ++h) { const f32x4 wi = *(const LAS f32x4*)(sc + 64 + 32 * ks + 16 * h + 4 * fq);
-#pragma unroll
-                for (int q = 0; q < 4; ++q) { const int s = 32 * ks + 16 * h + 4 * fq + q;
-                    const unsigned short raw = den_item ? (unsigned short)(fr == 0 ? 0x3F80 : 0) : proj[(size_t)ROWOF(s) * NPROJ + vcol];
-                    vf[ks][4 * h + q] = (short)raw; vv[4 * h + q] = bf2f(raw) * wi[q]; } }
+                unsigned w0 = vraw[4 * ks + 2 * h], w1 = vraw[4 * ks + 2 * h + 1];
+                if (den_item) { w0 = w1 = (fr == 0) ? 0x3F803F80u : 0u; }
+                vw[2 * h] = w0; vw[2 * h + 1] = w1;
+                vv[4 * h + 0] = bflo(w0) * wi[0]; vv[4 * h + 1] = bfhi(w0) * wi[1]; vv[4 * h + 2] = bflo(w1) * wi[2]; vv[4 * h + 3] = bfhi(w1) * wi[3]; }
+            vf[ks] = __builtin_bit_cast(bf16x8, vw);
             wvf[ks] = pack8((f32x4){vv[0], vv[1], vv[2], vv[3]}, (f32x4){vv[4], vv[5], vv[6], vv[7]}); }
         bf16x8 cf[4];
 #pragma unroll
@@ -468,9 +492,9 @@
         for (int tb = 0; tb < 4; ++tb) {
             const int t = tb * 16 + fr;
             bf16x8 qf[4];
-            { const bf16_t* rp = proj + (size_t)ROWOF(t) * NPROJ + C_Q + hd * 128 + fq * 4;
-#pragma unroll
-              for (int kc = 0; kc < 4; ++kc) { const s16x4 lo = *(const s16x4*)(rp + 32 * kc), hi = *(const s16x4*)(rp + 32 * kc + 16); qf[kc] = __builtin_shufflevector(lo, hi, 0, 1, 2, 3, 4, 5, 6, 7); } }
+#pragma unroll
+            for (int kc = 0; kc < 4; ++kc) qf[kc] = qpre[kc];
+            if (tb < 3) LOAD_Q(c, tb + 1); else LOAD_Q(cn, 0);
             f32x4 S[4];
 #pragma unroll
             for (int sb = 0; sb < 4; ++sb) { f32x4 acc = (f32x4){0.f, 0.f, 0.f, 0.f}; const LAS unsigned char* kp = kimg + (sb * 16 + fr) * KIMG_STRIDE + fq * 8;
@@ -500,12 +524,13 @@
             nm = nm * *(const LAS f32x4*)(sc + 192 + tb * 16 + 4 * fq);
 #pragma unroll
             for (int ks = 0; ks < 2; ++ks) nm = MFMA16(pack8(S[2 * ks], S[2 * ks + 1]), vf[ks], nm);
+            if (tb == 2) asm volatile("s_waitcnt vmcnt(0)" ::: "memory");
 #pragma unroll
             for (int jj = 0; jj < 4; ++jj) { const int tt = tb * 16 + fq * 4 + jj;
-                if (c > 0 || tt >= 48) { const int row = ROWOF(tt);
+                if (c > 0 || tt >= 48) { const int row = ROWOF(c, tt);
                     if (!den_item) NUM[(size_t)row * 1024 + hd * 256 + sl * 16 + fr] = (bf16_t)(cvt_pk(nm[jj], 0.f) & 0xffffu);
                     else if (fr == 0) DEN[row * 4 + hd] = nm[jj]; } }
-            if (den_item && fq == 0 && (c > 0 || t >= 48)) MT[ROWOF(t) * 4 + hd] = mt;
+            if (den_item && fq == 0 && (c > 0 || t >= 48)) MT[ROWOF(c, t) * 4 + hd] = mt;
         }
 #pragma unroll
         for (int dt = 0; dt < 8; ++dt) { f32x4 cc = C[dt] * w_old;
@@ -516,50 +541,53 @@
             C[dt] = cc; }
         m_st = m_new;
         asm volatile("s_waitcnt lgkmcnt(0)" ::: "memory");
+    }
 #undef ROWOF
-    }
-}
-__device__ __forceinline__ void mlstm_phase(const Args& a, LAS unsigned char* lds, int wave, int lane) {
+#undef LOAD_CHUNK
+#undef K_DMA
+#undef LOAD_Q
+}
+__device__ __forceinline__ void mlstm_phase(const PArgs& a, LAS unsigned char* lds, int wave, int lane) {
     if (wave >= MLSTM_WAVES) return;
-    LAS unsigned char* kimg = lds + wave * MWAVE_BYTES;
-    for (int it = wave * (int)gridDim.x + (int)blockIdx.x; it < 32 * 17; it += MLSTM_WAVES * (int)gridDim.x) mlstm_item(a, it / 17, it % 17, kimg, lane);
-}
-
-__device__ __forceinline__ void cat_phase(const Args& a, int layer, int wave, int lane) {
-    const bf16_t* proj = (const bf16_t*)(a.ws + WS_PROJ); const bf16_t* NUM = (const bf16_t*)(a.ws + WS_NUM);
-    const float* DEN = (const float*)(a.ws + WS_DEN); const float* MT = (const float*)(a.ws + WS_MT);
-    bf16_t* XA = (bf16_t*)(a.ws + WS_XA);
-    const float* mnw = a.mnw + layer * 1024; const float* cw = a.cw + layer * 3 * 1024;
+    LAS unsigned char* kbase = lds + wave * MWAVE_BYTES;
+    for (int it = wave * (int)gridDim.x + (int)blockIdx.x; it < 32 * 17; it += MLSTM_WAVES * (int)gridDim.x) mlstm_item(a, it / 17, it % 17, kbase, lane);
+}
+
+__device__ __forceinline__ void cat_phase(const PArgs& a, int layer, int wave, int lane) {
+    const GAS bf16_t* proj = (const GAS bf16_t*)(a.ws + WS_PROJ); const GAS bf16_t* NUM = (const GAS bf16_t*)(a.ws + WS_NUM);
+    const GAS float* DEN = (const GAS float*)(a.ws + WS_DEN); const GAS float* MT = (const GAS float*)(a.ws + WS_MT);
+    GAS bf16_t* XA = (GAS bf16_t*)(a.ws + WS_XA);
+    const GAS float* mnw = a.mnw + layer * 1024; const GAS float* cw = a.cw + layer * 3 * 1024;
     const int gw = blockIdx.x * NWAVES + wave, NGW = gridDim.x * NWAVES;
     for (int m = gw; m < MTOT; m += NGW) {
         int p1, p2;
         if (m < MREAL) { const int t = m & (SEQ - 1), b = m >> 11; p1 = t >= 1 ? m - 1 : MREAL + b * 16 + 15; p2 = t >= 2 ? m - 2 : MREAL + b * 16 + 14 + t; }
         else { const int j = (m - MREAL) & 15; p1 = j >= 1 ? m - 1 : -1; p2 = j >= 2 ? m - 2 : -1; }
-        const bf16_t* pr = proj + (size_t)m * NPROJ; const bf16_t* pr1 = proj + (size_t)(p1 < 0 ? m : p1) * NPROJ; const bf16_t* pr2 = proj + (size_t)(p2 < 0 ? m : p2) * NPROJ;
+        const GAS bf16_t* pr = proj + (size_t)m * NPROJ; const GAS bf16_t* pr1 = proj + (size_t)(p1 < 0 ? m : p1) * NPROJ; const GAS bf16_t* pr2 = proj + (size_t)(p2 < 0 ? m : p2) * NPROJ;
         const float z1 = p1 < 0 ? 0.f : 1.f, z2 = p2 < 0 ? 0.f : 1.f;
 #pragma unroll
         for (int j = 0; j < 4; ++j) {
             const int c = lane * 4 + 256 * j;
-            const u32x2 nv = *(const u32x2*)(NUM + (size_t)m * 1024 + c);
+            const u32x2 nv = *(const GAS u32x2*)(NUM + (size_t)m * 1024 + c);
             const float den = DEN[m * 4 + j], mt = MT[m * 4 + j];
             const float sc = 1.0f / fmaxf(fabsf(den), __expf(-mt));
             float h0 = bflo(nv.x) * sc, h1 = bfhi(nv.x) * sc, h2 = bflo(nv.y) * sc, h3 = bfhi(nv.y) * sc;
             const float r = rsqrtf(wave_sum((h0 * h0 + h1 * h1) + (h2 * h2 + h3 * h3)) * (1.0f / DV) + EPS);
-            const f32x4 w4 = *(const f32x4*)(mnw + c);
-            const u32x2 ogv = *(const u32x2*)(pr + C_OG + c);
+            const f32x4 w4 = *(const GAS f32x4*)(mnw + c);
+            const u32x2 ogv = *(const GAS u32x2*)(pr + C_OG + c);
             const float s0 = 1.0f / (1.0f + __expf(-bflo(ogv.x))), s1 = 1.0f / (1.0f + __expf(-bfhi(ogv.x))), s2 = 1.0f / (1.0f + __expf(-bflo(ogv.y))), s3 = 1.0f / (1.0f + __expf(-bfhi(ogv.y)));
             u32x2 o; o.x = cvt_pk(s0 * h0 * r * w4[0], s1 * h1 * r * w4[1]); o.y = cvt_pk(s2 * h2 * r * w4[2], s3 * h3 * r * w4[3]);
-            *(u32x2*)(XA + (size_t)m * D + c) = o;
-            const u32x2 u0 = *(const u32x2*)(pr + C_U + c), g0 = *(const u32x2*)(pr + C_GC + c), gb = *(const u32x2*)(pr + C_GB + c);
-            const u32x2 u1 = *(const u32x2*)(pr1 + C_U + c), g1 = *(const u32x2*)(pr1 + C_GC + c), u2 = *(const u32x2*)(pr2 + C_U + c), g2 = *(const u32x2*)(pr2 + C_GC + c);
-            const f32x4 k0 = *(const f32x4*)(cw + c), k1 = *(const f32x4*)(cw + 1024 + c), k2 = *(const f32x4*)(cw + 2048 + c);
+            *(GAS u32x2*)(XA + (size_t)m * D + c) = o;
+            const u32x2 u0 = *(const GAS u32x2*)(pr + C_U + c), g0 = *(const GAS u32x2*)(pr + C_GC + c), gb = *(const GAS u32x2*)(pr + C_GB + c);
+            const u32x2 u1 = *(const GAS u32x2*)(pr1 + C_U + c), g1 = *(const GAS u32x2*)(pr1 + C_GC + c), u2 = *(const GAS u32x2*)(pr2 + C_U + c), g2 = *(const GAS u32x2*)(pr2 + C_GC + c);
+            const f32x4 k0 = *(const GAS f32x4*)(cw + c), k1 = *(const GAS f32x4*)(cw + 1024 + c), k2 = *(const GAS f32x4*)(cw + 2048 + c);
             float cv[4];
             cv[0] = z2 * bflo(u2.x) * bflo(g2.x) * k0[0] + z1 * bflo(u1.x) * bflo(g1.x) * k1[0] + bflo(u0.x) * bflo(g0.x) * k2[0];
             cv[1] = z2 * bfhi(u2.x) * bfhi(g2.x) * k0[1] + z1 * bfhi(u1.x) * bfhi(g1.x) * k1[1] + bfhi(u0.x) * bfhi(g0.x) * k2[1];
             cv[2] = z2 * bflo(u2.y) * bflo(g2.y) * k0[2] + z1 * bflo(u1.y) * bflo(g1.y) * k1[2] + bflo(u0.y) * bflo(g0.y) * k2[2];
             cv[3] = z2 * bfhi(u2.y) * bfhi(g2.y) * k0[3] + z1 * bfhi(u1.y) * bfhi(g1.y) * k1[3] + bfhi(u0.y) * bfhi(g0.y) * k2[3];
             u32x2 oc; oc.x = cvt_pk(bflo(gb.x) * cv[0], bfhi(gb.x) * cv[1]); oc.y = cvt_pk(bflo(gb.y) * cv[2], bfhi(gb.y) * cv[3]);
-            *(u32x2*)(XA + (size_t)m * D + 1024 + c) = oc;
+            *(GAS u32x2*)(XA + (size_t)m * D + 1024 + c) = oc;
         }
     }
 }
@@ -568,9 +596,12 @@
 #define MK_PER_PHASE 0
 #endif
 
-__device__ __forceinline__ Args launder(const Args& s) { Args r = s;
+__device__ __forceinline__ PArgs launder(const Args& s) { Args r = s;
     asm volatile("" : "+s"(r.x), "+s"(r.meta), "+s"(r.nmw), "+s"(r.win), "+s"(r.bg), "+s"(r.cw), "+s"(r.mnw), "+s"(r.wout), "+s"(r.nfw), "+s"(r.wg), "+s"(r.wu), "+s"(r.wd), "+s"(r.nfin), "+s"(r.out), "+s"(r.ws));
-    return r; }
+    PArgs q; q.x = (const GAS float*)r.x; q.meta = (const GAS float*)r.meta; q.nmw = (const GAS float*)r.nmw; q.win = (const GAS float*)r.win; q.bg = (const GAS float*)r.bg; q.cw = (const GAS float*)r.cw;
+    q.mnw = (const GAS float*)r.mnw; q.wout = (const GAS float*)r.wout; q.nfw = (const GAS float*)r.nfw; q.wg = (const GAS float*)r.wg; q.wu = (const GAS float*)r.wu; q.wd = (const GAS float*)r.wd; q.nfin = (const GAS float*)r.nfin;
+    q.out = (GAS float*)r.out; q.ws = (GAS unsigned char*)r.ws;
+    return q; }
 constexpr int N_PHASES = 17;
 
 __global__ void __launch_bounds__(NTHREADS, 2) hymba_fwd(Args a_in) {
@@ -589,30 +620,30 @@
 #endif
 #define DUP(n) for (int rep_ = 0; rep_ < ((PROBE == (n)) ? 2 : 1); ++rep_)
 #define SEAM(k) do { if (IN(k) && IN((k) + 1)) { if ((k) == 0) cg::this_grid().sync(); else xcd_barrier(bar); if (PROBE == 9) xcd_barrier(bar); } } while (0)
-    if (IN(0)) { const Args a = launder(a_in); DUP(1) { weights_phase(a, lds, wave, LANE()); __syncthreads(); } norm_phase<0>(a, 0, lds, wave, LANE()); __syncthreads(); }
+    if (IN(0)) { const PArgs a = launder(a_in); DUP(1) { weights_phase(a, lds, wave, LANE()); __syncthreads(); } norm_phase<0>(a, 0, lds, wave, LANE()); __syncthreads(); }
     SEAM(0);
 #pragma unroll
     for (int l = 0; l < 2; ++l) {
         const int p0 = 1 + 8 * l;
-        if (IN(p0 + 0)) DUP(2) { const Args a = launder(a_in); pg8::Gemm g{(const bf16_t*)(a.ws + WS_XA), (const bf16_t*)(a.ws + WS_WT_IN + l * SZ_WT_IN), MPAD, NPROJ, D}; pg8::StaticOrder S; S.init(MPAD, NPROJ, G, bid);
-            EpiProj E{(bf16_t*)(a.ws + WS_PROJ)}; pg8::gemm_phase<EpiProj, pg8::StaticOrder, true, true>(lds, g, S, E, wave); }
+        if (IN(p0 + 0)) DUP(2) { const PArgs a = launder(a_in); pg8::Gemm g{(const bf16_t*)(const unsigned char*)(a.ws + WS_XA), (const bf16_t*)(const unsigned char*)(a.ws + WS_WT_IN + l * SZ_WT_IN), MPAD, NPROJ, D}; pg8::StaticOrder S; S.init(MPAD, NPROJ, G, bid);
+            EpiProj E{(GAS bf16_t*)(a.ws + WS_PROJ)}; pg8::gemm_phase<EpiProj, pg8::StaticOrder, true, true>(lds, g, S, E, wave); }
         SEAM(p0 + 0);
-        if (IN(p0 + 1)) DUP(3) { const Args a = launder(a_in); mlstm_phase(a, lds, wave, LANE()); __syncthreads(); }
+        if (IN(p0 + 1)) DUP(3) { const PArgs a = launder(a_in); mlstm_phase(a, lds, wave, LANE()); __syncthreads(); }
         SEAM(p0 + 1);
-        if (IN(p0 + 2)) DUP(4) { const Args a = launder(a_in); cat_phase(a, l, wave, LANE()); }
+        if (IN(p0 + 2)) DUP(4) { const PArgs a = launder(a_in); cat_phase(a, l, wave, LANE()); }
         SEAM(p0 + 2);
-        if (IN(p0 + 3)) { const Args a = launder(a_in); pg8::Gemm g{(const bf16_t*)(a.ws + WS_XA), (const bf16_t*)(a.ws + WS_WT_OUT + l * SZ_WT_OUT), MPAD, D, D}; pg8::StaticOrder S; S.init(MPAD, D, G, bid);
-            EpiResid E{a.out, (float*)(a.ws + WS_HMETA)}; pg8::gemm_phase<EpiResid, pg8::StaticOrder, true, true>(lds, g, S, E, wave); }
+        if (IN(p0 + 3)) { const PArgs a = launder(a_in); pg8::Gemm g{(const bf16_t*)(const unsigned char*)(a.ws + WS_XA), (const bf16_t*)(const unsigned char*)(a.ws + WS_WT_OUT + l * SZ_WT_OUT), MPAD, D, D}; pg8::StaticOrder S; S.init(MPAD, D, G, bid);
+            EpiResid E{a.out, (GAS float*)(a.ws + WS_HMETA)}; pg8::gemm_phase<EpiResid, pg8::StaticOrder, true, true>(lds, g, S, E, wave); }
         SEAM(p0 + 3);
-        if (IN(p0 + 4)) DUP(5) { const Args a = launder(a_in); norm_phase<2>(a, l, lds, wave, LANE()); }
+        if (IN(p0 + 4)) DUP(5) { const PArgs a = launder(a_in); norm_phase<2>(a, l, lds, wave, LANE()); }
         SEAM(p0 + 4);
-        if (IN(p0 + 5)) DUP(6) { const Args a = launder(a_in); pg8::Gemm g{(const bf16_t*)(a.ws + WS_XA), (const bf16_t*)(a.ws + WS_WT_GU + l * SZ_WT_GU), MPAD, NGU, D}; pg8::StaticOrder S; S.init(MPAD, NGU, G, bid);
-            EpiSwiglu E{(bf16_t*)(a.ws + WS_PROJ)}; pg8::gemm_phase<EpiSwiglu, pg8::StaticOrder, true, true>(lds, g, S, E, wave); }
+        if (IN(p0 + 5)) DUP(6) { const PArgs a = launder(a_in); pg8::Gemm g{(const bf16_t*)(const unsigned char*)(a.ws + WS_XA), (const bf16_t*)(const unsigned char*)(a.ws + WS_WT_GU + l * SZ_WT_GU), MPAD, NGU, D}; pg8::StaticOrder S; S.init(MPAD, NGU, G, bid);
+            EpiSwiglu E{(GAS bf16_t*)(a.ws + WS_PROJ)}; pg8::gemm_phase<EpiSwiglu, pg8::StaticOrder, true, true>(lds, g, S, E, wave); }
         SEAM(p0 + 5);
-        if (IN(p0 + 6)) { const Args a = launder(a_in); pg8::Gemm g{(const bf16_t*)(a.ws + WS_PROJ), (const bf16_t*)(a.ws + WS_WT_DN + l * SZ_WT_DN), MPAD, D, DFF}; pg8::StaticOrder S; S.init(MPAD, D, G, bid);
-            EpiResid E{a.out, (float*)(a.ws + WS_HMETA)}; pg8::gemm_phase<EpiResid, pg8::StaticOrder, true, true>(lds, g, S, E, wave); }
+        if (IN(p0 + 6)) { const PArgs a = launder(a_in); pg8::Gemm g{(const bf16_t*)(const unsigned char*)(a.ws + WS_PROJ), (const bf16_t*)(const unsigned char*)(a.ws + WS_WT_DN + l * SZ_WT_DN), MPAD, D, DFF}; pg8::StaticOrder S; S.init(MPAD, D, G, bid);
+            EpiResid E{a.out, (GAS float*)(a.ws + WS_HMETA)}; pg8::gemm_phase<EpiResid, pg8::StaticOrder, true, true>(lds, g, S, E, wave); }
         SEAM(p0 + 6);
-        if (IN(p0 + 7)) { const Args a = launder(a_in); if (l == 0) { norm_phase<1>(a, 1, lds, wave, LANE()); __syncthreads(); } else norm_phase<3>(a, 0, lds, wave, LANE()); }
+        if (IN(p0 + 7)) { const PArgs a = launder(a_in); if (l == 0) { norm_phase<1>(a, 1, lds, wave, LANE()); __syncthreads(); } else norm_phase<3>(a, 0, lds, wave, LANE()); }
         if (l == 0) SEAM(p0 + 7);
     }
 #undef IN
```

After: 4.420 ms. 9.6% less time.
